# Optimization experiments

Hardware: AMD Instinct MI355X
Metric: run time of the kernel (lower is better)

The kernel has to match this reference:

```python
"""Four-layer hybrid decoder trunk (causal).

Even layers: RMSNorm -> one combined input projection whose columns are split between
  (A) a Griffin RG-LRU recurrent head group (16 block-diagonal heads, width D/2) and
  (B) a multi-scale causal pooling mixer (4 channel groups, windows 2/4/8/16, width D/2);
  their outputs are concatenated and passed through one output projection.
Odd layers: RMSNorm -> native sparse attention (compressed / selected top-k / sliding-window
  branches, each with its own K/V, merged by sigmoid gates), ALiBi distance penalty.
Every layer: RMSNorm -> squared-ReLU MLP (4*D) -> gated per-layer input embedding add.
Final RMSNorm.

Inputs: x (BATCH, SEQ, D_MODEL), p (DEPTH, BATCH, SEQ, 256), plus parameters.
Output: (BATCH, SEQ, D_MODEL).
"""
import jax, jax.numpy as jnp
from jax import lax
import numpy as np

D_MODEL = 2048
BATCH = 4
SEQ = 4096
DEPTH = 4

PLE_DIM = 256
D_FF = 4 * D_MODEL
EPS = 1e-6
NEG = -1e30
FORCE_BONUS = 1e6

LRU_WIDTH = D_MODEL // 2
LRU_HEADS = 16
LRU_HEAD_DIM = LRU_WIDTH // LRU_HEADS
CONV_WIDTH = 4
LRU_C = 8.0
POOL_WIDTH = D_MODEL // 2
POOL_WINDOWS = (2, 4, 8, 16)
POOL_GROUPS = len(POOL_WINDOWS)
POOL_GROUP_DIM = POOL_WIDTH // POOL_GROUPS
AB_IN = 2 * LRU_WIDTH + POOL_WIDTH
AB_MIX = LRU_WIDTH + POOL_WIDTH

N_HEADS = 16
HEAD_DIM = D_MODEL // N_HEADS
N_KV = 4
HPG = N_HEADS // N_KV
KV_WIDTH = N_KV * HEAD_DIM
CMP_LEN = 32
CMP_STRIDE = 16
CMP_HIDDEN = 512
SEL_LEN = 64
SEL_TOPN = 16
WINDOW = 512
N_BRANCH = 3
Q_BLOCK = 32
C_MIX = N_HEADS * HEAD_DIM
C_IN = C_MIX + 6 * KV_WIDTH + N_BRANCH * N_HEADS

N_EVEN = (DEPTH + 1) // 2
N_ODD = DEPTH // 2


def rmsnorm(x, g):
    xf = x.astype(jnp.float32)
    y = xf * lax.rsqrt(jnp.mean(xf * xf, axis=-1, keepdims=True) + EPS)
    return (y * g.astype(jnp.float32)).astype(x.dtype)


def alibi_slopes():
    h = jnp.arange(1, N_HEADS + 1, dtype=jnp.float32)
    return jnp.exp2(-8.0 * h / N_HEADS).reshape(N_KV, HPG)


def causal_conv(x, w, b):
    S = x.shape[1]
    xp = jnp.pad(x, ((0, 0), (CONV_WIDTH - 1, 0), (0, 0)))
    out = b
    for k in range(CONV_WIDTH):
        out = out + xp[:, k:k + S] * w[k]
    return out


def _lin_combine(c1, c2):
    a1, b1 = c1
    a2, b2 = c2
    return a1 * a2, a2 * b1 + b2


def rg_lru(x, w_r, b_r, w_i, b_i, lam):
    B, S, W = x.shape
    xf = x.astype(jnp.float32)
    xh = xf.reshape(B, S, LRU_HEADS, LRU_HEAD_DIM)
    r = jax.nn.sigmoid(jnp.einsum('bshi,hij->bshj', xh, w_r.astype(jnp.float32)).reshape(B, S, W) + b_r.astype(jnp.float32))
    i = jax.nn.sigmoid(jnp.einsum('bshi,hij->bshj', xh, w_i.astype(jnp.float32)).reshape(B, S, W) + b_i.astype(jnp.float32))
    log_a = -LRU_C * r * jax.nn.softplus(-lam.astype(jnp.float32))
    a = jnp.exp(log_a)
    bvals = jnp.sqrt(-jnp.expm1(2.0 * log_a)) * (i * xf)
    _, h = lax.associative_scan(_lin_combine, (a, bvals), axis=1)
    return h.astype(x.dtype)


def pool_mixer(u, w, scale):
    B, S, _ = u.shape
    ug = u.astype(jnp.float32).reshape(B, S, POOL_GROUPS, POOL_GROUP_DIM)
    cs = jnp.cumsum(ug, axis=1)
    t = jnp.arange(S)
    outs = []
    for g, win in enumerate(POOL_WINDOWS):
        c = cs[:, :, g]
        prev = jnp.pad(c, ((0, 0), (win, 0), (0, 0)))[:, :S]
        cnt = jnp.minimum(t + 1, win).astype(jnp.float32)[None, :, None]
        outs.append((c - prev) / cnt - ug[:, :, g])
    d = jnp.stack(outs, axis=2)
    y = jnp.einsum('bsgi,gij->bsgj', d, w.astype(jnp.float32)).reshape(B, S, POOL_WIDTH)
    return (y * scale.astype(jnp.float32)).astype(u.dtype)


def ab_mixer(hn, w_in, conv_w, conv_b, w_r, b_r, w_i, b_i, lam, pool_w, pool_scale, w_out):
    z = hn @ w_in
    xr, gate, u = jnp.split(z, [LRU_WIDTH, 2 * LRU_WIDTH], axis=-1)
    xr = causal_conv(xr, conv_w, conv_b)
    y_lru = rg_lru(xr, w_r, b_r, w_i, b_i, lam) * jax.nn.gelu(gate)
    y_pool = pool_mixer(u, pool_w, pool_scale)
    return jnp.concatenate([y_lru, y_pool], axis=-1) @ w_out


def compress(kv, pos, w1, w2):
    S = kv.shape[1]
    n_cmp = (S - CMP_LEN) // CMP_STRIDE + 1
    idx = jnp.arange(n_cmp)[:, None] * CMP_STRIDE + jnp.arange(CMP_LEN)[None, :]
    blocks = kv[:, idx] + pos[None, None, :, None, :]
    hid = jax.nn.gelu(jnp.einsum('bnlgd,ldf->bngf', blocks, w1))
    return jnp.einsum('bngf,fd->bngd', hid, w2)


def nsa_mixer(hn, w_in, pos_k, w1_k, w2_k, pos_v, w1_v, w2_v, w_out):
    B, S, _ = hn.shape
    z = hn @ w_in
    splits = np.cumsum([C_MIX] + [KV_WIDTH] * 6).tolist()
    q, kc, vc, ks, vs, kw, vw, gl = jnp.split(z, splits, axis=-1)
    q = q.reshape(B, S, N_KV, HPG, HEAD_DIM) * (HEAD_DIM ** -0.5)
    kv_shape = (B, S, N_KV, HEAD_DIM)
    kc, vc, ks, vs, kw, vw = [a.reshape(kv_shape) for a in (kc, vc, ks, vs, kw, vw)]
    gates = jax.nn.sigmoid(gl.astype(jnp.float32)).reshape(B, S, N_BRANCH, N_KV, HPG)

    k_cmp = compress(kc, pos_k, w1_k, w2_k).astype(jnp.float32)
    v_cmp = compress(vc, pos_v, w1_v, w2_v).astype(jnp.float32)
    n_cmp = k_cmp.shape[1]
    n_sel = S // SEL_LEN
    top_n = min(SEL_TOPN, n_sel)
    cmp_start = jnp.arange(n_cmp) * CMP_STRIDE
    cmp_end = cmp_start + CMP_LEN - 1
    sel_start = jnp.arange(n_sel) * SEL_LEN
    ov = ((cmp_start[:, None] < sel_start[None, :] + SEL_LEN) & (cmp_start[:, None] + CMP_LEN > sel_start[None, :])).astype(jnp.float32)
    ks_blocks = ks.reshape(B, n_sel, SEL_LEN, N_KV, HEAD_DIM).transpose(0, 3, 1, 2, 4)
    vs_blocks = vs.reshape(B, n_sel, SEL_LEN, N_KV, HEAD_DIM).transpose(0, 3, 1, 2, 4)
    kw_pad = jnp.pad(kw, ((0, 0), (WINDOW, 0), (0, 0), (0, 0)))
    vw_pad = jnp.pad(vw, ((0, 0), (WINDOW, 0), (0, 0), (0, 0)))
    slopes = alibi_slopes()
    n_qblk = S // Q_BLOCK
    q_blocks = q.reshape(B, n_qblk, Q_BLOCK, N_KV, HPG, HEAD_DIM).swapaxes(0, 1)
    g_blocks = gates.reshape(B, n_qblk, Q_BLOCK, N_BRANCH, N_KV, HPG).swapaxes(0, 1)
    bi = jnp.arange(B)[:, None, None, None]
    gi = jnp.arange(N_KV)[None, :, None, None]
    jj = jnp.arange(n_sel)

    def one_block(args):
        blk, qb, gb = args
        t0 = blk * Q_BLOCK
        t = t0 + jnp.arange(Q_BLOCK)
        qf = qb.astype(jnp.float32)
        dist_c = (t[:, None] - cmp_end[None, :]).astype(jnp.float32)
        valid_c = dist_c >= 0
        s_c = jnp.einsum('bqghd,bngd->bghqn', qf, k_cmp) - slopes[None, :, :, None, None] * dist_c
        s_c = jnp.where(valid_c, s_c, NEG)
        p_c = jnp.where(valid_c, jax.nn.softmax(s_c, axis=-1), 0.0)
        o_c = jnp.einsum('bghqn,bngd->bqghd', p_c, v_cmp)
        imp = jnp.einsum('bghqn,nm->bgqm', p_c, ov)
        cur = t // SEL_LEN
        forced = (jj[None, :] == 0) | (jj[None, :] == cur[:, None]) | (jj[None, :] == cur[:, None] - 1)
        causal_s = sel_start[None, :] <= t[:, None]
        imp = jnp.where(forced, imp + FORCE_BONUS, imp)
        imp = jnp.where(causal_s, imp, NEG)
        _, idx = lax.top_k(imp, top_n)
        k_g = ks_blocks[bi, gi, idx].astype(jnp.float32)
        v_g = vs_blocks[bi, gi, idx].astype(jnp.float32)
        pos = idx[..., None] * SEL_LEN + jnp.arange(SEL_LEN)
        dist_s = (t[None, None, :, None, None] - pos).astype(jnp.float32)[:, :, None]
        s_s = jnp.einsum('bqghd,bgqnkd->bghqnk', qf, k_g) - slopes[None, :, :, None, None, None] * dist_s
        s_s = jnp.where(dist_s >= 0, s_s, NEG).reshape(B, N_KV, HPG, Q_BLOCK, top_n * SEL_LEN)
        p_s = jax.nn.softmax(s_s, axis=-1).reshape(B, N_KV, HPG, Q_BLOCK, top_n, SEL_LEN)
        o_s = jnp.einsum('bghqnk,bgqnkd->bqghd', p_s, v_g)
        kwb = lax.dynamic_slice_in_dim(kw_pad, t0, WINDOW + Q_BLOCK, axis=1).astype(jnp.float32)
        vwb = lax.dynamic_slice_in_dim(vw_pad, t0, WINDOW + Q_BLOCK, axis=1).astype(jnp.float32)
        s_pos = t0 - WINDOW + jnp.arange(WINDOW + Q_BLOCK)
        dist_w = t[:, None] - s_pos[None, :]
        valid_w = (dist_w >= 0) & (dist_w < WINDOW) & (s_pos[None, :] >= 0)
        s_w = jnp.einsum('bqghd,bkgd->bghqk', qf, kwb) - slopes[None, :, :, None, None] * dist_w.astype(jnp.float32)
        p_w = jax.nn.softmax(jnp.where(valid_w, s_w, NEG), axis=-1)
        o_w = jnp.einsum('bghqk,bkgd->bqghd', p_w, vwb)
        o = gb[:, :, 0, :, :, None] * o_c + gb[:, :, 1, :, :, None] * o_s + gb[:, :, 2, :, :, None] * o_w
        return o.astype(hn.dtype)

    o = lax.map(one_block, (jnp.arange(n_qblk), q_blocks, g_blocks))
    o = o.swapaxes(0, 1).reshape(B, S, C_MIX)
    return o @ w_out


def setup_inputs(seed: int = 0) -> dict:
    key = jax.random.key(seed)
    keys = iter(jax.random.split(key, 48))

    def nrm(shape, scale):
        return jax.random.normal(next(keys), shape, jnp.float32) * scale

    def gain(shape):
        return 1.0 + nrm(shape, 0.05)

    u = jax.random.uniform(next(keys), (N_EVEN, LRU_WIDTH), jnp.float32, 0.9, 0.999)
    s = u ** (1.0 / LRU_C)
    lam = jnp.log(s) - jnp.log1p(-s)
    return {
        'x': nrm((BATCH, SEQ, D_MODEL), 1.0),
        'p': nrm((DEPTH, BATCH, SEQ, PLE_DIM), 1.0),
        'ln_mix_g': gain((DEPTH, D_MODEL)),
        'ab_w_in': nrm((N_EVEN, D_MODEL, AB_IN), D_MODEL ** -0.5),
        'ab_conv_w': nrm((N_EVEN, CONV_WIDTH, LRU_WIDTH), CONV_WIDTH ** -0.5),
        'ab_conv_b': nrm((N_EVEN, LRU_WIDTH), 0.01),
        'ab_w_rgate': nrm((N_EVEN, LRU_HEADS, LRU_HEAD_DIM, LRU_HEAD_DIM), LRU_HEAD_DIM ** -0.5),
        'ab_b_rgate': nrm((N_EVEN, LRU_WIDTH), 0.1),
        'ab_w_igate': nrm((N_EVEN, LRU_HEADS, LRU_HEAD_DIM, LRU_HEAD_DIM), LRU_HEAD_DIM ** -0.5),
        'ab_b_igate': nrm((N_EVEN, LRU_WIDTH), 0.1),
        'ab_lambda': lam,
        'ab_pool_w': nrm((N_EVEN, POOL_GROUPS, POOL_GROUP_DIM, POOL_GROUP_DIM), POOL_GROUP_DIM ** -0.5),
        'ab_pool_scale': gain((N_EVEN, POOL_WIDTH)),
        'ab_w_out': nrm((N_EVEN, AB_MIX, D_MODEL), AB_MIX ** -0.5),
        'c_w_in': nrm((N_ODD, D_MODEL, C_IN), D_MODEL ** -0.5),
        'c_cmp_pos_k': nrm((N_ODD, CMP_LEN, HEAD_DIM), 0.02),
        'c_cmp_w1_k': nrm((N_ODD, CMP_LEN, HEAD_DIM, CMP_HIDDEN), (CMP_LEN * HEAD_DIM) ** -0.5),
        'c_cmp_w2_k': nrm((N_ODD, CMP_HIDDEN, HEAD_DIM), CMP_HIDDEN ** -0.5),
        'c_cmp_pos_v': nrm((N_ODD, CMP_LEN, HEAD_DIM), 0.02),
        'c_cmp_w1_v': nrm((N_ODD, CMP_LEN, HEAD_DIM, CMP_HIDDEN), (CMP_LEN * HEAD_DIM) ** -0.5),
        'c_cmp_w2_v': nrm((N_ODD, CMP_HIDDEN, HEAD_DIM), CMP_HIDDEN ** -0.5),
        'c_w_out': nrm((N_ODD, C_MIX, D_MODEL), C_MIX ** -0.5),
        'ln_mlp_g': gain((DEPTH, D_MODEL)),
        'mlp_w_up': nrm((DEPTH, D_MODEL, D_FF), D_MODEL ** -0.5),
        'mlp_w_down': nrm((DEPTH, D_FF, D_MODEL), D_FF ** -0.5),
        'ln_ple_g': gain((DEPTH, D_MODEL)),
        'ple_w_gate': nrm((DEPTH, D_MODEL, D_MODEL), D_MODEL ** -0.5),
        'ple_w_proj': nrm((DEPTH, PLE_DIM, D_MODEL), PLE_DIM ** -0.5),
        'ln_final_g': gain((D_MODEL,)),
    }


def reference(x, p, ln_mix_g, ab_w_in, ab_conv_w, ab_conv_b, ab_w_rgate, ab_b_rgate, ab_w_igate, ab_b_igate, ab_lambda, ab_pool_w, ab_pool_scale, ab_w_out, c_w_in, c_cmp_pos_k, c_cmp_w1_k, c_cmp_w2_k, c_cmp_pos_v, c_cmp_w1_v, c_cmp_w2_v, c_w_out, ln_mlp_g, mlp_w_up, mlp_w_down, ln_ple_g, ple_w_gate, ple_w_proj, ln_final_g):
    h = x
    for i in range(DEPTH):
        j = i // 2
        hn = rmsnorm(h, ln_mix_g[i])
        if i % 2 == 0:
            h = h + ab_mixer(hn, ab_w_in[j], ab_conv_w[j], ab_conv_b[j], ab_w_rgate[j], ab_b_rgate[j], ab_w_igate[j], ab_b_igate[j], ab_lambda[j], ab_pool_w[j], ab_pool_scale[j], ab_w_out[j])
        else:
            h = h + nsa_mixer(hn, c_w_in[j], c_cmp_pos_k[j], c_cmp_w1_k[j], c_cmp_w2_k[j], c_cmp_pos_v[j], c_cmp_w1_v[j], c_cmp_w2_v[j], c_w_out[j])
        hn = rmsnorm(h, ln_mlp_g[i])
        h = h + jnp.square(jax.nn.relu(hn @ mlp_w_up[i])) @ mlp_w_down[i]
        gate = jax.nn.sigmoid(rmsnorm(h, ln_ple_g[i]) @ ple_w_gate[i])
        h = h + gate * (p[i] @ ple_w_proj[i])
    return rmsnorm(h, ln_final_g)
```

## Files before the change

kernel.hip:

```cpp
#include <hip/hip_runtime.h>
#include <hip/hip_cooperative_groups.h>
#include <cstdio>
namespace cg = cooperative_groups;

#ifndef REP_ATTN
#define REP_ATTN 1
#endif
#ifndef REP_LRU
#define REP_LRU 1
#endif
#ifndef REP_P0
#define REP_P0 1
#endif
#ifndef REP_UP
#define REP_UP 1
#endif
#ifndef MK_ONE_LAUNCH
#define MK_ONE_LAUNCH 1
#endif

#define LAS __attribute__((address_space(3)))
typedef unsigned short bf16_t;
typedef short bf16x8 __attribute__((ext_vector_type(8)));
typedef float f32x4 __attribute__((ext_vector_type(4)));
typedef float f32x2 __attribute__((ext_vector_type(2)));
typedef unsigned u32x4 __attribute__((ext_vector_type(4)));
typedef unsigned u32x2 __attribute__((ext_vector_type(2)));

constexpr int T_TOK = 16384, DM = 2048, SEQ = 4096, NB = 4, DFF = 8192, PLE = 256;
constexpr int AB_IN = 3072, C_IN = 5168, C_INP = 5376;
constexpr float EPSV = 1e-6f;
constexpr float LOG2E = 1.4426950408889634f;

__device__ __forceinline__ unsigned f2bf(float f) { unsigned u = __builtin_bit_cast(unsigned, f); return (u + 0x7fffu + ((u >> 16) & 1u)) >> 16; }
__device__ __forceinline__ unsigned pk2(float lo, float hi) { unsigned r; asm volatile("v_cvt_pk_bf16_f32 %0, %1, %2" : "=v"(r) : "v"(lo), "v"(hi)); return r; }
__device__ __forceinline__ float bf2f(unsigned short b) { return __builtin_bit_cast(float, ((unsigned)b) << 16); }
__device__ __forceinline__ float bflo(unsigned w) { return __builtin_bit_cast(float, w << 16); }
__device__ __forceinline__ float bfhi(unsigned w) { return __builtin_bit_cast(float, w & 0xffff0000u); }
__device__ __forceinline__ float shx(float v, int lane, int o) { return __builtin_bit_cast(float, __builtin_amdgcn_ds_bpermute((lane ^ o) << 2, __builtin_bit_cast(int, v))); }
__device__ __forceinline__ float wave_sum(float v, int lane) {
#pragma unroll
    for (int o = 1; o < 64; o <<= 1) v += shx(v, lane, o);
    return v;
}
__device__ __forceinline__ float sigmoidf_(float x) { return 1.0f / (1.0f + __expf(-x)); }
__device__ __forceinline__ float gelu_tanh(float x) {
    const float u = 0.7978845608028654f * (x + 0.044715f * x * x * x);
    const float e = __expf(2.0f * u);
    const float th = 1.0f - 2.0f / (e + 1.0f);
    return 0.5f * x * (1.0f + th);
}

__device__ __forceinline__ unsigned char* opqp(unsigned char* p) { asm volatile("" : "+s"(p)); return p; }
__device__ __forceinline__ int opq(int v) { asm volatile("" : "+s"(v)); return v; }
__device__ __forceinline__ int opaque_tid() { int t = threadIdx.x; asm volatile("" : "+v"(t)); return t; }
namespace pg8 {
constexpr int BM = 256, BK = 64, HALF = 128, HTB = HALF * BK * 2, STAGE_BYTES = 8 * HTB, NXCD = 8, WGM = 8;
__host__ __device__ __forceinline__ int lds_byte(int r, int c) { const int st = (r >> 4) * 2 + (c >> 5), rr = r & 15, cc = c & 31, ob = rr * 64 + cc * 2; return st * 1024 + (ob ^ (((ob >> 9) & 1) << 5)); }
__host__ __device__ __forceinline__ void stage_rc(int b, int& R, int& C) { const int st = b / 1024, sb = b % 1024, swz = sb ^ (((sb >> 9) & 1) << 5); R = (st >> 1) * 16 + swz / 64; C = (st & 1) * 32 + (swz % 64) / 2; }
__host__ __device__ __forceinline__ int perm32(int rho) { const int n = rho >> 4, i = rho & 15; return 8 * (i >> 2) + 4 * n + (i & 3); }

struct Unit { int pm, pn; };
struct Gemm { const bf16_t* A; const bf16_t* Bt; int M, N, K, lda, ldb; };

struct StaticOrder {
    int nM, nN, nwg, G, c;
    __device__ void init(int M, int N, int G_, int c_) { nM = M / BM; nN = N / BM; nwg = nM * nN; G = G_; c = c_; }
    __device__ bool next(int i, Unit& u) const {
        const long L = (long)i * G + c; if (L >= nwg || c < 0) return false;
        int wgid = (int)L; { const int q = nwg / NXCD, r = nwg % NXCD, xcd = wgid % NXCD, off = wgid / NXCD; wgid = (xcd < r ? xcd * (q + 1) : r * (q + 1) + (xcd - r) * q) + off; }
        const int nig = WGM * nN, gid = wgid / nig, fm = gid * WGM, gsz = (nM - fm) < WGM ? (nM - fm) : WGM;
        u.pm = fm + ((wgid % nig) % gsz); u.pn = (wgid % nig) / gsz; return true;
    }
};

template <class Epi, class Sched>
__device__ __forceinline__ void gemm_phase(LAS unsigned char* lds, const Gemm g, const Sched& S, const Epi& E) {
    const int tid = opaque_tid(), wid = __builtin_amdgcn_readfirstlane(tid >> 6), lane = tid & 63, wr = wid >> 2, wc = wid & 3, fr = lane & 15, fq = lane >> 4;
    const int K = g.K, nt = K / BK;
    unsigned voffA[2], voffB[2];
#pragma unroll
    for (int i = 0; i < 2; ++i) { int R, C; stage_rc(tid * 16 + i * 8192, R, C); const int Rb = Epi::PERM ? ((R & ~31) + perm32(R & 31)) : R;
        voffA[i] = (unsigned)(R * g.lda + C) * 2u; voffB[i] = (unsigned)(Rb * g.ldb + C) * 2u; }
    const size_t kstep = (size_t)(BK * 2);
    const size_t hstepA = (size_t)HALF * g.lda * 2, hstepB = (size_t)HALF * g.ldb * 2;
    const size_t tstepA = 2 * hstepA, tstepB = 2 * hstepB;
    const unsigned ldsw = (unsigned)wid * 1024u;
    const int aoff = lds_byte(wr * 64 + fr, fq * 8), boff = lds_byte(wc * 32 + fr, fq * 8);
#define PG8_SA(b, h) (((b) * 2 + (h)) * HTB)
#define PG8_SB(b, h) ((4 + (b) * 2 + (h)) * HTB)
#define PG8_STAGE(bufoff, gbase, voff) do { _Pragma("unroll") for (int _i = 0; _i < 2; ++_i) \
        __builtin_amdgcn_global_load_lds((const unsigned*)((const char*)(gbase) + (voff)[_i]), (LAS unsigned*)(lds + (bufoff) + ldsw + _i * 8192), 16, 0, 0); } while (0)
#define PG8_LDA(dst, b, h) do { _Pragma("unroll") for (int m = 0; m < 4; ++m) _Pragma("unroll") for (int k = 0; k < 2; ++k) dst[m][k] = *(const LAS bf16x8*)(lds + PG8_SA(b, h) + aoff + m * 2048 + k * 1024); } while (0)
#define PG8_LDB(dst, b, h) do { _Pragma("unroll") for (int n = 0; n < 2; ++n) _Pragma("unroll") for (int k = 0; k < 2; ++k) dst[n][k] = *(const LAS bf16x8*)(lds + PG8_SB(b, h) + boff + n * 2048 + k * 1024); } while (0)
#define PG8_MMA(ai, bj, At, Bt) do { __builtin_amdgcn_s_setprio(1); _Pragma("unroll") for (int m = 0; m < 4; ++m) _Pragma("unroll") for (int n = 0; n < 2; ++n) _Pragma("unroll") for (int k = 0; k < 2; ++k) \
        acc[ai][bj][m][n] = __builtin_amdgcn_mfma_f32_16x16x32_bf16(Bt[n][k], At[m][k], acc[ai][bj][m][n], 0, 0, 0); __builtin_amdgcn_s_setprio(0); } while (0)
#define PG8_WAIT_V(n) asm volatile("s_waitcnt vmcnt(" #n ")" ::: "memory")
#define PG8_WAIT_L(n) asm volatile("s_waitcnt lgkmcnt(" #n ")" ::: "memory")
#define PG8_BAR __builtin_amdgcn_s_barrier()
#define PG8_SCHED __builtin_amdgcn_sched_barrier(0)
    Unit cur, nxt; int ui = 0;
    if (!S.next(0, cur)) return;
    f32x4 acc[2][2][4][2];
#pragma unroll
    for (int a = 0; a < 2; ++a)
#pragma unroll
        for (int b = 0; b < 2; ++b)
#pragma unroll
            for (int m = 0; m < 4; ++m)
#pragma unroll
                for (int n = 0; n < 2; ++n) acc[a][b][m][n] = (f32x4){0.f, 0.f, 0.f, 0.f};
    bf16x8 At[4][2], B0[2][2], B1[2][2];
    const char* cA = (const char*)g.A + (size_t)cur.pm * tstepA; const char* cB = (const char*)g.Bt + (size_t)cur.pn * tstepB;
    PG8_STAGE(PG8_SB(0, 0), cB, voffB); PG8_STAGE(PG8_SB(0, 1), cB + hstepB, voffB); PG8_STAGE(PG8_SA(0, 0), cA, voffA); PG8_STAGE(PG8_SA(0, 1), cA + hstepA, voffA);
    if (wr == 1) PG8_BAR;
    PG8_WAIT_V(2); PG8_BAR;
    PG8_STAGE(PG8_SB(1, 0), cB + kstep, voffB); PG8_STAGE(PG8_SA(1, 0), cA + kstep, voffA); PG8_STAGE(PG8_SB(1, 1), cB + hstepB + kstep, voffB);
    PG8_WAIT_V(6); PG8_BAR;
    for (;;) {
        const bool has_next = S.next(ui + 1, nxt);
        const char* nA = has_next ? (const char*)g.A + (size_t)nxt.pm * tstepA : cA; const char* nB = has_next ? (const char*)g.Bt + (size_t)nxt.pn * tstepB : cB;
        for (int t = 0; t < nt; t += 2) {
            const bool last = (t == nt - 2);
            const char* a1 = cA + (size_t)(t + 1) * kstep;
            const char* a2 = last ? nA : cA + (size_t)(t + 2) * kstep; const char* b2 = last ? nB : cB + (size_t)(t + 2) * kstep;
            const char* a3 = a2 + kstep; const char* b3 = b2 + kstep;
            PG8_LDB(B0, 0, 0); PG8_LDB(B1, 0, 1); PG8_SCHED; PG8_LDA(At, 0, 0); PG8_STAGE(PG8_SA(1, 1), a1 + hstepA, voffA);
            PG8_WAIT_V(8); PG8_WAIT_L(0); PG8_BAR; PG8_MMA(0, 0, At, B0); PG8_MMA(0, 1, At, B1); PG8_BAR; PG8_SCHED;
            PG8_LDA(At, 0, 1); PG8_STAGE(PG8_SB(0, 0), b2, voffB); PG8_STAGE(PG8_SB(0, 1), b2 + hstepB, voffB); PG8_STAGE(PG8_SA(0, 0), a2, voffA);
            PG8_WAIT_V(8); PG8_WAIT_L(0); PG8_BAR; PG8_MMA(1, 0, At, B0); PG8_MMA(1, 1, At, B1); PG8_BAR; PG8_SCHED;
            PG8_LDB(B0, 1, 0); PG8_LDB(B1, 1, 1); PG8_SCHED; PG8_LDA(At, 1, 0); PG8_STAGE(PG8_SA(0, 1), a2 + hstepA, voffA);
            PG8_WAIT_V(8); PG8_WAIT_L(0); PG8_BAR; PG8_MMA(0, 0, At, B0); PG8_MMA(0, 1, At, B1); PG8_BAR; PG8_SCHED;
            PG8_LDA(At, 1, 1); PG8_STAGE(PG8_SB(1, 0), b3, voffB); PG8_STAGE(PG8_SB(1, 1), b3 + hstepB, voffB); PG8_STAGE(PG8_SA(1, 0), a3, voffA);
            PG8_WAIT_V(8); PG8_WAIT_L(0); PG8_BAR; PG8_MMA(1, 0, At, B0); PG8_MMA(1, 1, At, B1); PG8_BAR; PG8_SCHED;
        }
        if (wr == 0) PG8_BAR;
        { const int tl = opaque_tid() & 63; E(acc, cur, wr, wc, tl & 15, tl >> 4); }
        if (!has_next) break;
#pragma unroll
        for (int a = 0; a < 2; ++a)
#pragma unroll
            for (int b = 0; b < 2; ++b)
#pragma unroll
                for (int m = 0; m < 4; ++m)
#pragma unroll
                    for (int n = 0; n < 2; ++n) acc[a][b][m][n] = (f32x4){0.f, 0.f, 0.f, 0.f};
        cur = nxt; cA = nA; cB = nB; ++ui;
        if (wr == 1) PG8_BAR;
    }
    PG8_WAIT_V(0);
    PG8_BAR;
#undef PG8_SA
#undef PG8_SB
#undef PG8_STAGE
#undef PG8_LDA
#undef PG8_LDB
#undef PG8_MMA
#undef PG8_WAIT_V
#undef PG8_WAIT_L
#undef PG8_BAR
#undef PG8_SCHED
}
}
using pg8::Unit; using pg8::HALF; using pg8::BM;


#define XB_TMO      128
#define XB_XCNT(j)  (256  + 64 * (j))
#define XB_XSUB(j)  (1280 + 64 * (j))
#define XB_XGEN(j)  (2304 + 64 * (j))
#define XB_TOP      3328
#define XB_TOPGEN   3392
#define XCD_BAR_WORDS 3456
#define XB_SPIN_CAP (1u << 18)
__device__ __forceinline__ unsigned xb_ld(unsigned* p)              { return __hip_atomic_load(p, __ATOMIC_RELAXED, __HIP_MEMORY_SCOPE_AGENT); }
__device__ __forceinline__ unsigned xb_add(unsigned* p, unsigned v) { return __hip_atomic_fetch_add(p, v, __ATOMIC_RELAXED, __HIP_MEMORY_SCOPE_AGENT); }
__device__ __forceinline__ unsigned xb_xcc_id() { return (unsigned)__builtin_amdgcn_s_getreg((3 << 11) | 20) & 0xFu; }
#define XB_SPIN(cond, bar) do { unsigned _sp = 0; while (cond) { __builtin_amdgcn_s_sleep(1); \
    if ((++_sp & 255u) == 0u) { if (xb_ld(&(bar)[XB_TMO])) break; if (_sp > XB_SPIN_CAP) { atomicAdd(&(bar)[XB_TMO], 1u); break; } } } } while (0)
struct XcdBarrier { unsigned* bar; unsigned x; volatile LAS unsigned* st; };
__device__ __forceinline__ XcdBarrier xcd_barrier_post(unsigned* bar, volatile LAS unsigned* st) {
    XcdBarrier b; b.bar = bar; b.x = xb_xcc_id(); b.st = st;
    if (threadIdx.x == 0) (void)xb_add(&bar[XB_XCNT(b.x)], 1u);
    return b;
}
__device__ __forceinline__ void xcd_barrier_complete(unsigned* bar, unsigned x, unsigned& nloc, unsigned& nx) {
    const unsigned G = gridDim.x * gridDim.y * gridDim.z;
    unsigned sum, cnt, mine, sp = 0u;
    for (;;) {
        sum = 0u; cnt = 0u; mine = 0u;
#pragma unroll
        for (unsigned j = 0; j < 16; ++j) { const unsigned c = xb_ld(&bar[XB_XCNT(j)]); sum += c; cnt += (c > 0u) ? 1u : 0u; mine = (j == x) ? c : mine; }
        if (sum == G) break;
        __builtin_amdgcn_s_sleep(1);
        if ((++sp & 255u) == 0u) { if (xb_ld(&bar[XB_TMO])) break; if (sp > XB_SPIN_CAP) { atomicAdd(&bar[XB_TMO], 1u); break; } }
    }
    nloc = mine > 0u ? mine : 1u; nx = cnt > 0u ? cnt : 1u;
}
__device__ __forceinline__ void xcd_barrier(const XcdBarrier& b) {
    asm volatile("s_waitcnt vmcnt(0)" ::: "memory");
    __syncthreads();
    if (threadIdx.x == 0) {
        unsigned* bar = b.bar;
        __builtin_amdgcn_s_waitcnt(0);
        unsigned nloc = b.st[0], nx = b.st[1];
        if (nloc == 0u) { xcd_barrier_complete(bar, b.x, nloc, nx); b.st[0] = nloc; b.st[1] = nx; }
        const unsigned old = xb_add(&bar[XB_XSUB(b.x)], 1u);
        const unsigned gen = old / nloc;
        if (old + 1u == (gen + 1u) * nloc) {
            __builtin_amdgcn_fence(__ATOMIC_RELEASE, "agent");
            asm volatile("s_waitcnt vmcnt(0)" ::: "memory");
            const unsigned og = xb_add(&bar[XB_TOP], 1u);
            const unsigned tg = og / nx;
            if (og + 1u == (tg + 1u) * nx) xb_add(&bar[XB_TOPGEN], 1u);
            else XB_SPIN(xb_ld(&bar[XB_TOPGEN]) == tg, bar);
            __builtin_amdgcn_fence(__ATOMIC_ACQUIRE, "agent");
            xb_add(&bar[XB_XGEN(b.x)], 1u);
            asm volatile("s_waitcnt vmcnt(0)" ::: "memory");
        } else {
            XB_SPIN(xb_ld(&bar[XB_XGEN(b.x)]) == gen, bar);
            __builtin_amdgcn_fence(__ATOMIC_ACQUIRE, "agent");
            asm volatile("s_waitcnt vmcnt(0)" ::: "memory");
        }
    }
    __syncthreads();
}

template <int ACT  > struct EpiBf16 {
    static constexpr bool PERM = true;
    bf16_t* O; int ldc; const float* bias;
    __device__ __forceinline__ void operator()(const f32x4 (&acc)[2][2][4][2], const Unit& u, int wr, int wc, int fr, int fq) const {
        const int row0 = u.pm * BM + wr * 64 + fr, col0 = u.pn * BM + wc * 32 + 8 * fq;
        f32x4 bv[2][2];
#pragma unroll
        for (int bj = 0; bj < 2; ++bj)
#pragma unroll
            for (int n = 0; n < 2; ++n) bv[bj][n] = (ACT == 2) ? *(const f32x4*)(bias + col0 + bj * HALF + 4 * n) : (f32x4){0.f, 0.f, 0.f, 0.f};
#pragma unroll
        for (int ai = 0; ai < 2; ++ai)
#pragma unroll
            for (int m = 0; m < 4; ++m) { bf16_t* rowp = O + (size_t)(row0 + ai * HALF + m * 16) * ldc + col0;
#pragma unroll
                for (int bj = 0; bj < 2; ++bj) { f32x4 v0 = acc[ai][bj][m][0] + bv[bj][0], v1 = acc[ai][bj][m][1] + bv[bj][1];
                    if (ACT == 1) {
#pragma unroll
                        for (int j = 0; j < 4; ++j) { const float a = fmaxf(v0[j], 0.f), b = fmaxf(v1[j], 0.f); v0[j] = a * a; v1[j] = b * b; } }
                    if (ACT == 2) {
#pragma unroll
                        for (int j = 0; j < 4; ++j) { v0[j] = gelu_tanh(v0[j]); v1[j] = gelu_tanh(v1[j]); } }
                    u32x4 w; w.x = pk2(v0[0], v0[1]); w.y = pk2(v0[2], v0[3]); w.z = pk2(v1[0], v1[1]); w.w = pk2(v1[2], v1[3]);
                    *(u32x4*)(rowp + bj * HALF) = w; } }
    }
};
template <int MODE> struct EpiF32 {
    static constexpr bool PERM = false;
    const float* base; float* out; const float* pp; int ldc;
    __device__ __forceinline__ void operator()(const f32x4 (&acc)[2][2][4][2], const Unit& u, int wr, int wc, int fr, int fq) const {
        const int row0 = u.pm * BM + wr * 64 + fr, col0 = u.pn * BM + wc * 32 + 4 * fq;
#pragma unroll
        for (int ai = 0; ai < 2; ++ai)
#pragma unroll
            for (int m = 0; m < 4; ++m) { const size_t off = (size_t)(row0 + ai * HALF + m * 16) * ldc + col0;
#pragma unroll
                for (int bj = 0; bj < 2; ++bj)
#pragma unroll
                    for (int n = 0; n < 2; ++n) { const size_t o2 = off + bj * HALF + n * 16; f32x4 a = acc[ai][bj][m][n];
                        if (MODE == 0) { a = a + *(const f32x4*)(base + o2); }
                        if (MODE == 1) { const f32x4 b = *(const f32x4*)(base + o2), p = *(const f32x4*)(pp + o2);
#pragma unroll
                            for (int j = 0; j < 4; ++j) a[j] = b[j] + sigmoidf_(a[j]) * p[j]; }
                        *(f32x4*)(out + o2) = a; }
                asm volatile("" ::: "memory"); }
    }
};
struct EpiNsa {
    static constexpr bool PERM = true;
    bf16_t *Q, *KC, *VC, *KS, *VST, *KW, *VWT; float* GL;
    __device__ __forceinline__ void operator()(const f32x4 (&acc)[2][2][4][2], const Unit& u, int wr, int wc, int fr, int fq) const {
        const int row0 = u.pm * BM + wr * 64 + fr; const int pn = u.pn;
#pragma unroll
        for (int ai = 0; ai < 2; ++ai)
#pragma unroll
            for (int m = 0; m < 4; ++m) { const int row = row0 + ai * HALF + m * 16; const int b = row >> 12, s = row & 4095;
#pragma unroll
                for (int bj = 0; bj < 2; ++bj) { const f32x4 v0 = acc[ai][bj][m][0], v1 = acc[ai][bj][m][1];
                    const int cl = bj * HALF + wc * 32 + 8 * fq;
                    if (pn < 8) { u32x4 w; w.x = pk2(v0[0], v0[1]); w.y = pk2(v0[2], v0[3]); w.z = pk2(v1[0], v1[1]); w.w = pk2(v1[2], v1[3]);
                        *(u32x4*)(Q + (size_t)row * 2048 + pn * 256 + cl) = w; }
                    else if (pn < 20) { const int k = (pn - 8) >> 1; const int c = ((pn - 8) & 1) * 256 + cl; const int g = c >> 7, d = c & 127;
                        if (k == 3 || k == 5) { bf16_t* dst = (k == 3 ? VST : VWT) + ((size_t)((b * 4 + g) * 128 + d)) * 4096 + s;
#pragma unroll
                            for (int j = 0; j < 4; ++j) { dst[(size_t)j * 4096] = (bf16_t)f2bf(v0[j]); dst[(size_t)(4 + j) * 4096] = (bf16_t)f2bf(v1[j]); } }
                        else { bf16_t* dst = (k == 0 ? KC : k == 1 ? VC : k == 2 ? KS : KW) + ((size_t)((b * 4 + g) * 4096 + s)) * 128 + d;
                            u32x4 w; w.x = pk2(v0[0], v0[1]); w.y = pk2(v0[2], v0[3]); w.z = pk2(v1[0], v1[1]); w.w = pk2(v1[2], v1[3]);
                            *(u32x4*)dst = w; } }
                    else { if (cl < 48) { float* dst = GL + (size_t)row * 48 + cl;
                            f32x4 a, c2;
#pragma unroll
                            for (int j = 0; j < 4; ++j) { a[j] = sigmoidf_(v0[j]); c2[j] = sigmoidf_(v1[j]); }
                            *(f32x4*)dst = a; *(f32x4*)(dst + 4) = c2; } } } }
    }
};
template <int TR> struct EpiCmp2 {
    static constexpr bool PERM = true;
    bf16_t* O;
    __device__ __forceinline__ void operator()(const f32x4 (&acc)[2][2][4][2], const Unit& u, int wr, int wc, int fr, int fq) const {
        const int row0 = u.pm * BM + wr * 64 + fr; const int cl = wc * 32 + 8 * fq;
#pragma unroll
        for (int ai = 0; ai < 2; ++ai)
#pragma unroll
            for (int m = 0; m < 4; ++m) { const int row = row0 + ai * HALF + m * 16; const f32x4 v0 = acc[ai][0][m][0], v1 = acc[ai][0][m][1];
                if (TR == 0) { u32x4 w; w.x = pk2(v0[0], v0[1]); w.y = pk2(v0[2], v0[3]); w.z = pk2(v1[0], v1[1]); w.w = pk2(v1[2], v1[3]);
                    *(u32x4*)(O + (size_t)row * 128 + cl) = w; }
                else { bf16_t* dst = O + ((size_t)((row >> 8) * 128 + cl)) * 256 + (row & 255);
#pragma unroll
                    for (int j = 0; j < 4; ++j) { dst[(size_t)j * 256] = (bf16_t)f2bf(v0[j]); dst[(size_t)(4 + j) * 256] = (bf16_t)f2bf(v1[j]); } } }
    }
};

constexpr size_t al256(size_t x) { return (x + 255) & ~(size_t)255; }
constexpr size_t SZ_WIN = (size_t)AB_IN * DM * 2, SZ_SQ = (size_t)DM * DM * 2, SZ_CIN = (size_t)C_INP * DM * 2, SZ_W1 = (size_t)512 * 4096 * 2, SZ_W2 = (size_t)256 * 512 * 2;
constexpr size_t SZ_UP = (size_t)DFF * DM * 2, SZ_WP = (size_t)DM * PLE * 2, SZ_WRI = (size_t)16 * 64 * 64 * 2, SZ_POOLT = (size_t)4 * 256 * 256 * 2, SZ_WU = (size_t)DM * 1024 * 2;
constexpr size_t WS_WIN = 0;
constexpr size_t WS_WOUT = WS_WIN + 2 * SZ_WIN;
constexpr size_t WS_CIN = WS_WOUT + 2 * SZ_SQ;
constexpr size_t WS_COUT = WS_CIN + 2 * SZ_CIN;
constexpr size_t WS_W1K = WS_COUT + 2 * SZ_SQ;
constexpr size_t WS_W1V = WS_W1K + 2 * SZ_W1;
constexpr size_t WS_W2K = WS_W1V + 2 * SZ_W1;
constexpr size_t WS_W2V = WS_W2K + 2 * SZ_W2;
constexpr size_t WS_WUP = WS_W2V + 2 * SZ_W2;
constexpr size_t WS_WDN = WS_WUP + 4 * SZ_UP;
constexpr size_t WS_WG = WS_WDN + 4 * SZ_UP;
constexpr size_t WS_WP = WS_WG + 4 * SZ_SQ;
constexpr size_t WS_WR = WS_WP + 4 * SZ_WP;
constexpr size_t WS_WI = WS_WR + 2 * SZ_WRI;
constexpr size_t WS_POOLT = WS_WI + 2 * SZ_WRI;
constexpr size_t WS_WU = WS_POOLT + 2 * SZ_POOLT;
constexpr size_t WS_PB = WS_WU + 2 * SZ_WU;
constexpr size_t WS_POSB = WS_PB + (size_t)4 * T_TOK * PLE * 2;
constexpr size_t WS_XN = WS_POSB + 8192;
constexpr size_t WS_YB = WS_XN + (size_t)T_TOK * DM * 2;
constexpr size_t WS_Z = WS_YB + (size_t)T_TOK * DM * 2;
constexpr size_t SZ_KV = (size_t)16 * 4096 * 128 * 2;
constexpr size_t Z_Q = 0, Z_KC = (size_t)T_TOK * DM * 2, Z_VC = Z_KC + SZ_KV, Z_KS = Z_VC + SZ_KV, Z_VST = Z_KS + SZ_KV, Z_KW = Z_VST + SZ_KV, Z_VWT = Z_KW + SZ_KV;
constexpr size_t Z_GL = Z_VWT + SZ_KV, Z_HIDK = Z_GL + (size_t)T_TOK * 48 * 4, Z_HIDV = Z_HIDK + (size_t)4096 * 512 * 2, Z_KCMP = Z_HIDV + (size_t)4096 * 512 * 2, Z_VCMPT = Z_KCMP + (size_t)4096 * 128 * 2;
constexpr size_t WS_BAR = WS_Z + (size_t)T_TOK * DFF * 2;
constexpr size_t WS_END = WS_BAR + XCD_BAR_WORDS * 4 + 256;
static_assert(Z_VCMPT + 4096 * 128 * 2 <= (size_t)T_TOK * DFF * 2, "z region");
static_assert(WS_END <= (size_t)1 << 30, "workspace");
constexpr int LDS_BYTES = pg8::STAGE_BYTES + 64;

struct Args { const float* in[29]; float* out; unsigned char* ws; int lo, hi, one, pad; };

__device__ __forceinline__ void titem_load(float (&v)[32], const float* W, int N, int ldw, int item, int lane) {
    const int nblk = (N + 31) / 32, kb = item / nblk, nb = item % nblk, k0 = 64 * kb, n0 = 32 * nb;
    const int nn = n0 + (lane & 31); const bool ok = nn < N;
    const float* p = W + (size_t)(k0 + (lane >> 5)) * ldw + nn;
#pragma unroll
    for (int i = 0; i < 32; ++i) v[i] = ok ? p[(size_t)(2 * i) * ldw] : 0.f;
}
__device__ __forceinline__ void titem_store(const float (&v)[32], int N, bf16_t* WT, int ldt, LAS float* scr, int item, int lane) {
    const int nblk = (N + 31) / 32, kb = item / nblk, nb = item % nblk, k0 = 64 * kb, n0 = 32 * nb;
#pragma unroll
    for (int i = 0; i < 32; ++i) scr[(2 * i + (lane >> 5)) * 33 + (lane & 31)] = v[i];
    asm volatile("s_waitcnt lgkmcnt(0)" ::: "memory");
    const int c = lane & 7;
#pragma unroll
    for (int j = 0; j < 4; ++j) { const int n = (lane >> 3) + 8 * j; const LAS float* s = scr + (8 * c) * 33 + n;
        u32x4 o; o.x = pk2(s[0 * 33], s[1 * 33]); o.y = pk2(s[2 * 33], s[3 * 33]); o.z = pk2(s[4 * 33], s[5 * 33]); o.w = pk2(s[6 * 33], s[7 * 33]);
        if (n0 + n < N) *(u32x4*)(WT + (size_t)(n0 + n) * ldt + k0 + 8 * c) = o; }
    asm volatile("s_waitcnt lgkmcnt(0)" ::: "memory");
}
__device__ __forceinline__ void conv_mat(const float* W, int K, int N, int ldw, bf16_t* WT, int ldt, LAS float* scr, int gw, int NGW, int lane, int& rot) {
    const int nitems = (K / 64) * ((N + 31) / 32);
    int it = gw - rot; if (it < 0) it += NGW;
    rot = (rot + nitems) % NGW;
    if (it >= nitems) return;
    float va[32], vb[32];
    titem_load(va, W, N, ldw, it, lane);
    for (;;) {
        const int n1 = it + NGW; if (n1 < nitems) titem_load(vb, W, N, ldw, n1, lane);
        titem_store(va, N, WT, ldt, scr, it, lane);
        if (n1 >= nitems) break;
        const int n2 = n1 + NGW; if (n2 < nitems) titem_load(va, W, N, ldw, n2, lane);
        titem_store(vb, N, WT, ldt, scr, n1, lane);
        if (n2 >= nitems) break;
        it = n2;
    }
}
__device__ __forceinline__ void conv_plain(const float* src, int rows, int ncols, int lds_, bf16_t* dst, int ldd, int gt, int NGT) {
    const int cpr = ncols / 8; const long total = (long)rows * cpr;
    for (long i = gt; i < total; i += NGT) { const int r = (int)(i / cpr), c = (int)(i % cpr) * 8;
        const f32x4 a = *(const f32x4*)(src + (size_t)r * lds_ + c), b = *(const f32x4*)(src + (size_t)r * lds_ + c + 4);
        u32x4 o; o.x = f2bf(a[0]) | (f2bf(a[1]) << 16); o.y = f2bf(a[2]) | (f2bf(a[3]) << 16); o.z = f2bf(b[0]) | (f2bf(b[1]) << 16); o.w = f2bf(b[2]) | (f2bf(b[3]) << 16);
        *(u32x4*)(dst + (size_t)r * ldd + c) = o; }
}
__device__ __forceinline__ void zero_fill16(unsigned char* p, size_t bytes, int gt, int NGT) {
    const u32x4 z = (u32x4){0u, 0u, 0u, 0u};
    for (size_t i = (size_t)gt * 16; i < bytes; i += (size_t)NGT * 16) *(u32x4*)(p + i) = z;
}

template <bool F32OUT>
__device__ __forceinline__ void rmsnorm_rows(const float* X, const float* g, bf16_t* O, float* OF, int bx, int NGW) {
    asm volatile("" ::: "memory"); const int tid = opaque_tid(), lane = tid & 63; const int gw = opq(bx) * 8 + __builtin_amdgcn_readfirstlane(tid >> 6);
    f32x4 gv[8];
#pragma unroll
    for (int j = 0; j < 8; ++j) gv[j] = *(const f32x4*)(g + (lane + 64 * j) * 4);
    for (int r = gw; r < T_TOK; r += NGW) {
        const float* xr = X + (size_t)r * DM; f32x4 v[8]; float s = 0.f;
#pragma unroll
        for (int j = 0; j < 8; ++j) { v[j] = *(const f32x4*)(xr + (lane + 64 * j) * 4); s += (v[j][0] * v[j][0] + v[j][1] * v[j][1]) + (v[j][2] * v[j][2] + v[j][3] * v[j][3]); }
        const float rstd = rsqrtf(wave_sum(s, lane) * (1.f / DM) + EPSV);
#pragma unroll
        for (int j = 0; j < 8; ++j) { const f32x4 y = v[j] * rstd * gv[j];
            if (F32OUT) *(f32x4*)(OF + (size_t)r * DM + (lane + 64 * j) * 4) = y;
            else { u32x2 w; w.x = pk2(y[0], y[1]); w.y = pk2(y[2], y[3]); *(u32x2*)(O + (size_t)r * DM + (lane + 64 * j) * 4) = w; } }
    }
}

__device__ __forceinline__ void lru_item(LAS unsigned char* lds, int item, const bf16_t* ZE, const float* conv_w, const float* conv_b,
                                         const bf16_t* WrT, const bf16_t* WiT, const float* b_r, const float* b_i, const float* lam, bf16_t* YB) {
    const int tid = opaque_tid(), w = __builtin_amdgcn_readfirstlane(tid >> 6), lane = tid & 63, fr = lane & 15, fq = lane >> 4;
    const int b = item >> 6, hh = (item >> 2) & 15, qq = item & 3;
    LAS unsigned char* XC = lds;
    LAS float* SEGA = (LAS float*)(lds + 36864);
    LAS float* SEGB = SEGA + 1024;
    LAS float* HIN = SEGB + 1024;
    const int co = tid & 7, tr = tid >> 3;
    float cw[4][8], cb[8];
#pragma unroll
    for (int k = 0; k < 4; ++k)
#pragma unroll
        for (int e = 0; e < 8; ++e) cw[k][e] = conv_w[k * 1024 + hh * 64 + co * 8 + e];
#pragma unroll
    for (int e = 0; e < 8; ++e) cb[e] = conv_b[hh * 64 + co * 8 + e];
    bf16x8 wrf[2], wif[2];
#pragma unroll
    for (int kk = 0; kk < 2; ++kk) { wrf[kk] = *(const bf16x8*)(WrT + ((size_t)hh * 64 + qq * 16 + fr) * 64 + kk * 32 + fq * 8); wif[kk] = *(const bf16x8*)(WiT + ((size_t)hh * 64 + qq * 16 + fr) * 64 + kk * 32 + fq * 8); }
    const int ch = hh * 64 + qq * 16 + fr;
    const float br = b_r[ch], bi = b_i[ch];
    const float lm = lam[ch]; float sp8; { const float e = __expf(-lm); const float ser = e * (1.f - e * (0.5f - e * (0.33333333f - e * 0.25f)));
        sp8 = 8.0f * ((-lm > 20.f) ? -lm : (e < 0.03f ? ser : __logf(1.0f + e))); }
    float carry = 0.f;
    const bf16_t* zb = ZE + (size_t)b * SEQ * AB_IN;
    for (int sc = 0; sc < 16; ++sc) {
        const int t0 = sc * 256;
        {
            float xin[7][8];
#pragma unroll
            for (int r = 0; r < 7; ++r) { const int t = t0 + tr * 4 - 3 + r;
                if (t >= 0) { const u32x4 v = *(const u32x4*)(zb + (size_t)t * AB_IN + hh * 64 + co * 8);
                    xin[r][0] = bflo(v.x); xin[r][1] = bfhi(v.x); xin[r][2] = bflo(v.y); xin[r][3] = bfhi(v.y); xin[r][4] = bflo(v.z); xin[r][5] = bfhi(v.z); xin[r][6] = bflo(v.w); xin[r][7] = bfhi(v.w); }
                else {
#pragma unroll
                    for (int e = 0; e < 8; ++e) xin[r][e] = 0.f; } }
#pragma unroll
            for (int q = 0; q < 4; ++q) { float o[8];
#pragma unroll
                for (int e = 0; e < 8; ++e) o[e] = cb[e] + cw[0][e] * xin[q][e] + cw[1][e] * xin[q + 1][e] + cw[2][e] * xin[q + 2][e] + cw[3][e] * xin[q + 3][e];
                u32x4 wv; wv.x = pk2(o[0], o[1]); wv.y = pk2(o[2], o[3]); wv.z = pk2(o[4], o[5]); wv.w = pk2(o[6], o[7]);
                *(LAS u32x4*)(XC + (tr * 4 + q) * 144 + co * 16) = wv; }
        }
        __syncthreads();
        float av[2][4], bv[2][4];
#pragma unroll
        for (int ml = 0; ml < 2; ++ml) { const int mt = w * 2 + ml;
            f32x4 ar = (f32x4){0.f, 0.f, 0.f, 0.f}, ai = ar;
#pragma unroll
            for (int kk = 0; kk < 2; ++kk) { const bf16x8 xa = *(const LAS bf16x8*)(XC + (mt * 16 + fr) * 144 + kk * 64 + fq * 16);
                ar = __builtin_amdgcn_mfma_f32_16x16x32_bf16(xa, wrf[kk], ar, 0, 0, 0); ai = __builtin_amdgcn_mfma_f32_16x16x32_bf16(xa, wif[kk], ai, 0, 0, 0); }
            float A = 1.f, Bc = 0.f;
#pragma unroll
            for (int r = 0; r < 4; ++r) { const int tok = mt * 16 + fq * 4 + r;
                const float xcv = bf2f(*(const LAS unsigned short*)(XC + tok * 144 + (qq * 16 + fr) * 2));
                const float rg = sigmoidf_(ar[r] + br), ig = sigmoidf_(ai[r] + bi);
                const float la = -rg * sp8; const float a = __expf(la); const float x2 = 2.f * la; const float em = (x2 > -0.3f) ? -x2 * (1.f + x2 * 0.5f * (1.f + x2 * 0.33333333f * (1.f + x2 * 0.25f * (1.f + x2 * 0.2f * (1.f + x2 * 0.16666667f))))) : 1.f - __expf(x2);
                const float mult = sqrtf(fmaxf(em, 0.f));
                av[ml][r] = a; bv[ml][r] = mult * ig * xcv;
                Bc = a * Bc + bv[ml][r]; A = A * a; }
            const int sg = mt * 4 + fq; SEGA[sg * 16 + fr] = A; SEGB[sg * 16 + fr] = Bc; }
        __syncthreads();
        if (w == 0 && lane < 16) { float h = carry;
#pragma unroll 8
            for (int sg = 0; sg < 64; ++sg) { HIN[sg * 16 + lane] = h; h = SEGA[sg * 16 + lane] * h + SEGB[sg * 16 + lane]; }
            carry = h; }
        __syncthreads();
#pragma unroll
        for (int ml = 0; ml < 2; ++ml) { const int mt = w * 2 + ml; float h = HIN[(mt * 4 + fq) * 16 + fr];
#pragma unroll
            for (int r = 0; r < 4; ++r) { const int t = t0 + mt * 16 + fq * 4 + r; h = av[ml][r] * h + bv[ml][r];
                const float gt = bf2f(zb[(size_t)t * AB_IN + 1024 + ch]);
                YB[((size_t)b * SEQ + t) * DM + ch] = (bf16_t)f2bf(h * gelu_tanh(gt)); } }
    }
    __syncthreads();
}
__device__ __forceinline__ void pool_item(int item, const bf16_t* ZE, const float* scale, bf16_t* YB) {
    const int tid = opaque_tid(), b = item >> 6, tch = item & 63, co = tid & 127, seg = tid >> 7;
    const int win = 2 << (co >> 5);
    float sc[8];
#pragma unroll
    for (int e = 0; e < 8; ++e) sc[e] = scale[co * 8 + e];
    const bf16_t* zb = ZE + (size_t)b * SEQ * AB_IN + 2048 + co * 8;
    const int ts = tch * 64 + seg * 16;
    float sum[8];
#pragma unroll
    for (int e = 0; e < 8; ++e) sum[e] = 0.f;
    for (int s = ts - win + 1; s < ts; ++s) if (s >= 0) { const u32x4 v = *(const u32x4*)(zb + (size_t)s * AB_IN);
        sum[0] += bflo(v.x); sum[1] += bfhi(v.x); sum[2] += bflo(v.y); sum[3] += bfhi(v.y); sum[4] += bflo(v.z); sum[5] += bfhi(v.z); sum[6] += bflo(v.w); sum[7] += bfhi(v.w); }
    for (int t = ts; t < ts + 16; ++t) {
        const u32x4 v = *(const u32x4*)(zb + (size_t)t * AB_IN);
        float x[8] = {bflo(v.x), bfhi(v.x), bflo(v.y), bfhi(v.y), bflo(v.z), bfhi(v.z), bflo(v.w), bfhi(v.w)};
        const float inv = 1.0f / (float)((t + 1) < win ? (t + 1) : win);
        float o[8];
#pragma unroll
        for (int e = 0; e < 8; ++e) { sum[e] += x[e]; o[e] = (sum[e] * inv - x[e]) * sc[e]; }
        u32x4 wv; wv.x = pk2(o[0], o[1]); wv.y = pk2(o[2], o[3]); wv.z = pk2(o[4], o[5]); wv.w = pk2(o[6], o[7]);
        *(u32x4*)(YB + ((size_t)b * SEQ + t) * DM + 1024 + co * 8) = wv;
        const int so = t - win + 1;
        if (so >= 0) { const u32x4 q = *(const u32x4*)(zb + (size_t)so * AB_IN);
            sum[0] -= bflo(q.x); sum[1] -= bfhi(q.x); sum[2] -= bflo(q.y); sum[3] -= bfhi(q.y); sum[4] -= bflo(q.z); sum[5] -= bfhi(q.z); sum[6] -= bflo(q.w); sum[7] -= bfhi(q.w); }
    }
}

constexpr int KT_PITCH = 272, VT_PITCH = 144;
constexpr int AL_KT = 0, AL_VT = 64 * KT_PITCH, AL_IMPA = 36864, AL_IMPB = AL_IMPA + 64 * 65 * 4, AL_SEL = AL_IMPB + 64 * 65 * 4, AL_UNI = AL_SEL + 512;
constexpr float QSCALE2 = 0.08838834764831845f * LOG2E;
constexpr float NEGB = -1e30f;

struct StageRegs { u32x4 k[2], v[2]; };
__device__ __forceinline__ void stage_load(StageRegs& R, const bf16_t* kbase, const bf16_t* vbase, int vpitch, int tid) {
    const int kr = tid >> 3, kc = tid & 7, vr = tid >> 2, vc = tid & 3;
    R.k[0] = *(const u32x4*)(kbase + kr * 128 + kc * 8); R.k[1] = *(const u32x4*)(kbase + kr * 128 + 64 + kc * 8);
    R.v[0] = *(const u32x4*)(vbase + (size_t)vr * vpitch + vc * 8); R.v[1] = *(const u32x4*)(vbase + (size_t)vr * vpitch + 32 + vc * 8);
}
__device__ __forceinline__ void stage_store(const StageRegs& R, LAS unsigned char* lds, int tid) {
    const int kr = tid >> 3, kc = tid & 7, vr = tid >> 2, vc = tid & 3;
    *(LAS u32x4*)(lds + AL_KT + kr * KT_PITCH + kc * 16) = R.k[0]; *(LAS u32x4*)(lds + AL_KT + kr * KT_PITCH + 128 + kc * 16) = R.k[1];
    *(LAS u32x4*)(lds + AL_VT + vr * VT_PITCH + vc * 16) = R.v[0]; *(LAS u32x4*)(lds + AL_VT + vr * VT_PITCH + 64 + vc * 16) = R.v[1];
}
template <int MODE>
__device__ __forceinline__ void attn_tile(LAS unsigned char* lds, const bf16x8 (&qf)[2][4], f32x4 (&O)[2][8], float (&m)[2], float (&l)[2], const int (&tpos)[2], float slope2,
                                          int kp0, int kstride, const bool (&selbit)[2], int fr, int fq, int wv, int tile64, int lane) {
    f32x4 s[2][4];
#pragma unroll
    for (int ci = 0; ci < 2; ++ci)
#pragma unroll
        for (int k4 = 0; k4 < 4; ++k4) s[ci][k4] = (f32x4){0.f, 0.f, 0.f, 0.f};
#pragma unroll
    for (int k4 = 0; k4 < 4; ++k4)
#pragma unroll
        for (int kk = 0; kk < 4; ++kk) { const bf16x8 kf = *(const LAS bf16x8*)(lds + AL_KT + (k4 * 16 + fr) * KT_PITCH + kk * 64 + fq * 16);
            s[0][k4] = __builtin_amdgcn_mfma_f32_16x16x32_bf16(kf, qf[0][kk], s[0][k4], 0, 0, 0);
            s[1][k4] = __builtin_amdgcn_mfma_f32_16x16x32_bf16(kf, qf[1][kk], s[1][k4], 0, 0, 0); }
#pragma unroll
    for (int ci = 0; ci < 2; ++ci) {
        float mx = NEGB;
#pragma unroll
        for (int k4 = 0; k4 < 4; ++k4)
#pragma unroll
            for (int j = 0; j < 4; ++j) { const int kidx = k4 * 16 + fq * 4 + j; const int dist = tpos[ci] - (kp0 + kstride * kidx);
                bool ok = dist >= 0; if (MODE == 3) ok = ok && dist < 512; if (MODE == 2) ok = ok && selbit[ci];
                const float sv = ok ? (s[ci][k4][j] * QSCALE2 - slope2 * (float)dist) : 2.0f * NEGB;
                s[ci][k4][j] = sv; mx = fmaxf(mx, sv); }
        if (MODE != 1) {
            mx = fmaxf(mx, shx(mx, lane, 16)); mx = fmaxf(mx, shx(mx, lane, 32));
            const float mn = fmaxf(m[ci], mx); const float alpha = exp2f(m[ci] - mn); m[ci] = mn;
            float ps = 0.f;
#pragma unroll
            for (int k4 = 0; k4 < 4; ++k4)
#pragma unroll
                for (int j = 0; j < 4; ++j) { const float p = exp2f(s[ci][k4][j] - mn); s[ci][k4][j] = p; ps += p; }
            l[ci] = l[ci] * alpha + ps;
            if (MODE != 0) {
#pragma unroll
                for (int dt = 0; dt < 8; ++dt) O[ci][dt] = O[ci][dt] * alpha; }
        } else {
#pragma unroll
            for (int k4 = 0; k4 < 4; ++k4) {
#pragma unroll
                for (int j = 0; j < 4; ++j) s[ci][k4][j] = exp2f(s[ci][k4][j] - m[ci]) * l[ci];
                float a = (s[ci][k4][0] + s[ci][k4][1]) + (s[ci][k4][2] + s[ci][k4][3]); float b3 = s[ci][k4][3];
                a += shx(a, lane, 1); a += shx(a, lane, 2); b3 += shx(b3, lane, 1); b3 += shx(b3, lane, 2);
                if ((fr & 3) == 0) { const int tl = wv * 8 + ci * 4 + (fr >> 2); const int ms = tile64 * 16 + k4 * 4 + fq;
                    ((LAS float*)(lds + AL_IMPA))[tl * 65 + ms] = a; ((LAS float*)(lds + AL_IMPB))[tl * 65 + ms + 1] = b3; } }
        }
    }
    if (MODE != 0) {
#pragma unroll
        for (int ks = 0; ks < 2; ++ks) {
            bf16x8 pf[2];
#pragma unroll
            for (int ci = 0; ci < 2; ++ci) { u32x4 w; w.x = pk2(s[ci][2 * ks][0], s[ci][2 * ks][1]); w.y = pk2(s[ci][2 * ks][2], s[ci][2 * ks][3]); w.z = pk2(s[ci][2 * ks + 1][0], s[ci][2 * ks + 1][1]); w.w = pk2(s[ci][2 * ks + 1][2], s[ci][2 * ks + 1][3]);
                pf[ci] = __builtin_bit_cast(bf16x8, w); }
#pragma unroll
            for (int dt = 0; dt < 8; ++dt) { const LAS unsigned char* vp = lds + AL_VT + (dt * 16 + fr) * VT_PITCH + (ks * 32 + fq * 4) * 2;
                const u32x2 lo = *(const LAS u32x2*)vp, hi = *(const LAS u32x2*)(vp + 32);
                const bf16x8 vf = __builtin_bit_cast(bf16x8, (u32x4){lo.x, lo.y, hi.x, hi.y});
                O[0][dt] = __builtin_amdgcn_mfma_f32_16x16x32_bf16(vf, pf[0], O[0][dt], 0, 0, 0);
                O[1][dt] = __builtin_amdgcn_mfma_f32_16x16x32_bf16(vf, pf[1], O[1][dt], 0, 0, 0); }
        }
    }
}

__device__ __forceinline__ void nsa_item(LAS unsigned char* lds, int b, int g, int tq, const bf16_t* Q, const bf16_t* KS, const bf16_t* VST, const bf16_t* KW, const bf16_t* VWT,
                                         const bf16_t* KCMP, const bf16_t* VCMPT, const float* GL, bf16_t* YB) {
    const int tid = opaque_tid(), wv = __builtin_amdgcn_readfirstlane(tid >> 6), lane = tid & 63, fr = lane & 15, fq = lane >> 4;
    const int t0 = tq * 64, bg = b * 4 + g, head = g * 4 + (fr & 3);
    LAS float* IMPA = (LAS float*)(lds + AL_IMPA);
    LAS unsigned long long* SEL = (LAS unsigned long long*)(lds + AL_SEL);
    LAS unsigned long long* UNI = (LAS unsigned long long*)(lds + AL_UNI);
    __syncthreads();
    for (int i = tid; i < 2 * 64 * 65; i += 512) IMPA[i] = 0.f;
    int tpos[2]; bf16x8 qf[2][4];
#pragma unroll
    for (int ci = 0; ci < 2; ++ci) { tpos[ci] = t0 + wv * 8 + ci * 4 + (fr >> 2);
        const bf16_t* qp = Q + ((size_t)(b * SEQ + tpos[ci])) * DM + head * 128 + fq * 8;
#pragma unroll
        for (int kk = 0; kk < 4; ++kk) qf[ci][kk] = *(const bf16x8*)(qp + kk * 32);
    }
    const float slope2 = exp2f(-0.5f * (float)(head + 1)) * LOG2E;
    f32x4 O[2][8]; float m[2], l[2]; bool selbit[2] = {true, true};
#pragma unroll
    for (int ci = 0; ci < 2; ++ci)
#pragma unroll
        for (int dt = 0; dt < 8; ++dt) { O[ci][dt] = (f32x4){0.f, 0.f, 0.f, 0.f}; }
    StageRegs R;
    const int ncmp = ((t0 + 32) >> 4) + 1, nct = (ncmp + 63) >> 6;
    const bf16_t* kcb = KCMP + (size_t)bg * 256 * 128; const bf16_t* vcb = VCMPT + (size_t)bg * 128 * 256;
    m[0] = m[1] = NEGB; l[0] = l[1] = 0.f;
    stage_load(R, kcb, vcb, 256, tid);
    for (int ct = 0; ct < nct; ++ct) {
        __syncthreads(); stage_store(R, lds, tid); __syncthreads();
        if (ct + 1 < nct) stage_load(R, kcb + (size_t)(ct + 1) * 64 * 128, vcb + (ct + 1) * 64, 256, tid);
        attn_tile<0>(lds, qf, O, m, l, tpos, slope2, 16 * (ct * 64) + 31, 16, selbit, fr, fq, wv, ct, lane);
    }
#pragma unroll
    for (int ci = 0; ci < 2; ++ci) { float lt = l[ci]; lt += shx(lt, lane, 16); lt += shx(lt, lane, 32); l[ci] = lt > 0.f ? 1.0f / lt : 0.f; }
    stage_load(R, kcb, vcb, 256, tid);
    for (int ct = 0; ct < nct; ++ct) {
        __syncthreads(); stage_store(R, lds, tid); __syncthreads();
        if (ct + 1 < nct) stage_load(R, kcb + (size_t)(ct + 1) * 64 * 128, vcb + (ct + 1) * 64, 256, tid);
        attn_tile<1>(lds, qf, O, m, l, tpos, slope2, 16 * (ct * 64) + 31, 16, selbit, fr, fq, wv, ct, lane);
    }
#pragma unroll
    for (int ci = 0; ci < 2; ++ci) { const float gc = GL[((size_t)(b * SEQ + tpos[ci])) * 48 + head];
        bf16_t* op = YB + ((size_t)(b * SEQ + tpos[ci])) * DM + head * 128 + fq * 4;
#pragma unroll
        for (int dt = 0; dt < 8; ++dt) { const f32x4 o = O[ci][dt] * gc; u32x2 w; w.x = pk2(o[0], o[1]); w.y = pk2(o[2], o[3]); *(u32x2*)(op + dt * 16) = w; O[ci][dt] = (f32x4){0.f, 0.f, 0.f, 0.f}; } }
    __syncthreads();
    {
        const int cur = tq; unsigned long long wun = 0ull;
#pragma unroll 1
        for (int tk = 0; tk < 8; ++tk) { const int tl = wv * 8 + tk;
            float v = IMPA[tl * 65 + lane] + IMPA[64 * 65 + tl * 65 + lane];
            if (lane == 0 || lane == cur || lane == cur - 1) v += 1e6f;
            if (lane > cur) v = NEGB;
            int rank = 0; const int vi = __builtin_bit_cast(int, v);
#pragma unroll
            for (int mm = 0; mm < 64; ++mm) { const float vm = __builtin_bit_cast(float, __builtin_amdgcn_readlane(vi, mm)); rank += ((vm > v) || (vm == v && mm < lane)) ? 1 : 0; }
            const unsigned long long mk = __ballot(rank < 16 && lane <= cur);
            wun |= mk;
            if (lane == 0) SEL[tl] = mk; }
        if (lane == 0) UNI[wv] = wun;
    }
    __syncthreads();
    unsigned long long selm[2], wun, bun = 0ull;
#pragma unroll
    for (int ci = 0; ci < 2; ++ci) selm[ci] = SEL[wv * 8 + ci * 4 + (fr >> 2)];
    wun = UNI[wv];
#pragma unroll
    for (int i = 0; i < 8; ++i) bun |= UNI[i];
    { const unsigned lo = __builtin_amdgcn_readfirstlane((unsigned)bun), hi = __builtin_amdgcn_readfirstlane((unsigned)(bun >> 32)); bun = ((unsigned long long)hi << 32) | lo;
      const unsigned lo2 = __builtin_amdgcn_readfirstlane((unsigned)wun), hi2 = __builtin_amdgcn_readfirstlane((unsigned)(wun >> 32)); wun = ((unsigned long long)hi2 << 32) | lo2; }
    const bf16_t* ksb = KS + (size_t)bg * SEQ * 128; const bf16_t* vsb = VST + (size_t)bg * 128 * SEQ;
    m[0] = m[1] = NEGB; l[0] = l[1] = 0.f;
    {
        unsigned long long rem = bun; int j = __builtin_ctzll(rem); rem &= rem - 1;
        stage_load(R, ksb + (size_t)j * 64 * 128, vsb + j * 64, SEQ, tid);
        for (;;) {
            __syncthreads(); stage_store(R, lds, tid); __syncthreads();
            const int jn = rem ? __builtin_ctzll(rem) : -1; if (jn >= 0) { rem &= rem - 1; stage_load(R, ksb + (size_t)jn * 64 * 128, vsb + jn * 64, SEQ, tid); }
            if ((wun >> j) & 1ull) { selbit[0] = (selm[0] >> j) & 1ull; selbit[1] = (selm[1] >> j) & 1ull;
                attn_tile<2>(lds, qf, O, m, l, tpos, slope2, j * 64, 1, selbit, fr, fq, wv, 0, lane); }
            if (jn < 0) break; j = jn;
        }
    }
#pragma unroll
    for (int ci = 0; ci < 2; ++ci) { float lt = l[ci]; lt += shx(lt, lane, 16); lt += shx(lt, lane, 32); const float gs = GL[((size_t)(b * SEQ + tpos[ci])) * 48 + 16 + head]; const float sc = lt > 0.f ? gs / lt : 0.f;
        bf16_t* op = YB + ((size_t)(b * SEQ + tpos[ci])) * DM + head * 128 + fq * 4;
#pragma unroll
        for (int dt = 0; dt < 8; ++dt) { const f32x4 o = O[ci][dt] * sc; const u32x2 pv = *(const u32x2*)(op + dt * 16); u32x2 w; w.x = pk2(bflo(pv.x) + o[0], bfhi(pv.x) + o[1]); w.y = pk2(bflo(pv.y) + o[2], bfhi(pv.y) + o[3]); *(u32x2*)(op + dt * 16) = w; O[ci][dt] = (f32x4){0.f, 0.f, 0.f, 0.f}; } }
    const bf16_t* kwb = KW + (size_t)bg * SEQ * 128; const bf16_t* vwb = VWT + (size_t)bg * 128 * SEQ;
    m[0] = m[1] = NEGB; l[0] = l[1] = 0.f; selbit[0] = selbit[1] = true;
    {
        const int j0 = tq >= 8 ? tq - 8 : 0;
        stage_load(R, kwb + (size_t)j0 * 64 * 128, vwb + j0 * 64, SEQ, tid);
        for (int j = j0; j <= tq; ++j) {
            __syncthreads(); stage_store(R, lds, tid); __syncthreads();
            if (j < tq) stage_load(R, kwb + (size_t)(j + 1) * 64 * 128, vwb + (j + 1) * 64, SEQ, tid);
            attn_tile<3>(lds, qf, O, m, l, tpos, slope2, j * 64, 1, selbit, fr, fq, wv, 0, lane);
        }
    }
#pragma unroll
    for (int ci = 0; ci < 2; ++ci) { float lt = l[ci]; lt += shx(lt, lane, 16); lt += shx(lt, lane, 32); const float gwv = GL[((size_t)(b * SEQ + tpos[ci])) * 48 + 32 + head]; const float sc = lt > 0.f ? gwv / lt : 0.f;
        bf16_t* op = YB + ((size_t)(b * SEQ + tpos[ci])) * DM + head * 128 + fq * 4;
#pragma unroll
        for (int dt = 0; dt < 8; ++dt) { const f32x4 o = O[ci][dt] * sc; const u32x2 pv = *(const u32x2*)(op + dt * 16); u32x2 w; w.x = pk2(bflo(pv.x) + o[0], bfhi(pv.x) + o[1]); w.y = pk2(bflo(pv.y) + o[2], bfhi(pv.y) + o[3]); *(u32x2*)(op + dt * 16) = w; } }
}

__global__ void __launch_bounds__(512) fwd_kernel(Args a) {
    extern __shared__ __attribute__((aligned(16))) unsigned char lds_raw[];
    LAS unsigned char* lds = (LAS unsigned char*)lds_raw;
    const int G = gridDim.x, bx = blockIdx.x;
    const int NGW = G * 8, NGT = G * 512;
#define GW() (opq(bx) * 8 + __builtin_amdgcn_readfirstlane(opaque_tid() >> 6))
    unsigned char* ws = a.ws;
    int ph = 0;
    { volatile LAS unsigned* MISC = (volatile LAS unsigned*)(lds + pg8::STAGE_BYTES); if (threadIdx.x < 16) MISC[threadIdx.x] = 0u; }
    __syncthreads();
    (void)xcd_barrier_post((unsigned*)(ws + WS_BAR), (volatile LAS unsigned*)(lds + pg8::STAGE_BYTES));
#ifndef ONLY
#define ONLY -1
#endif
#define EN(id) (ONLY < 0 || ONLY == (id))
#define ON() (ph >= a.lo && ph < a.hi)
#define SEAM() do { ++ph; if (a.one) { if (ph == 1) cg::this_grid().sync(); else { XcdBarrier bar; bar.bar = (unsigned*)(opqp(ws) + WS_BAR); bar.x = xb_xcc_id(); bar.st = (volatile LAS unsigned*)(lds + pg8::STAGE_BYTES); xcd_barrier(bar); } } } while (0)

    bf16_t* XN = (bf16_t*)(ws + WS_XN); bf16_t* YB = (bf16_t*)(ws + WS_YB); unsigned char* Z = ws + WS_Z;
    float* posb = (float*)(ws + WS_POSB);

    if (EN(0) && ON())
#pragma unroll 1
    for (int rp0 = 0; rp0 < REP_P0; ++rp0) {
        const int tid = opaque_tid(), lane = tid & 63, wave = __builtin_amdgcn_readfirstlane(tid >> 6), gw = bx * 8 + wave, gt = bx * 512 + tid;
        LAS float* scr = (LAS float*)(lds + wave * 8448);
        int rot = 0;
        for (int i = 0; i < 4; ++i) {
            conv_mat(a.in[23] + (size_t)i * DM * DFF, DM, DFF, DFF, (bf16_t*)(ws + WS_WUP + i * SZ_UP), DM, scr, gw, NGW, lane, rot);
            conv_mat(a.in[24] + (size_t)i * DFF * DM, DFF, DM, DM, (bf16_t*)(ws + WS_WDN + i * SZ_UP), DFF, scr, gw, NGW, lane, rot);
            conv_mat(a.in[26] + (size_t)i * DM * DM, DM, DM, DM, (bf16_t*)(ws + WS_WG + i * SZ_SQ), DM, scr, gw, NGW, lane, rot);
            conv_mat(a.in[27] + (size_t)i * PLE * DM, PLE, DM, DM, (bf16_t*)(ws + WS_WP + i * SZ_WP), PLE, scr, gw, NGW, lane, rot);
        }
        for (int j = 0; j < 2; ++j) {
            conv_mat(a.in[3] + (size_t)j * DM * AB_IN, DM, 2048, AB_IN, (bf16_t*)(ws + WS_WIN + j * SZ_WIN), DM, scr, gw, NGW, lane, rot);
            conv_mat(a.in[13] + (size_t)j * DM * DM, DM, DM, DM, (bf16_t*)(ws + WS_WOUT + j * SZ_SQ), DM, scr, gw, NGW, lane, rot);
            conv_mat(a.in[14] + (size_t)j * DM * C_IN, DM, C_IN, C_IN, (bf16_t*)(ws + WS_CIN + j * SZ_CIN), DM, scr, gw, NGW, lane, rot);
            conv_mat(a.in[21] + (size_t)j * DM * DM, DM, DM, DM, (bf16_t*)(ws + WS_COUT + j * SZ_SQ), DM, scr, gw, NGW, lane, rot);
            conv_mat(a.in[16] + (size_t)j * 4096 * 512, 4096, 512, 512, (bf16_t*)(ws + WS_W1K + j * SZ_W1), 4096, scr, gw, NGW, lane, rot);
            conv_mat(a.in[19] + (size_t)j * 4096 * 512, 4096, 512, 512, (bf16_t*)(ws + WS_W1V + j * SZ_W1), 4096, scr, gw, NGW, lane, rot);
            conv_mat(a.in[17] + (size_t)j * 512 * 128, 512, 128, 128, (bf16_t*)(ws + WS_W2K + j * SZ_W2), 512, scr, gw, NGW, lane, rot);
            conv_mat(a.in[20] + (size_t)j * 512 * 128, 512, 128, 128, (bf16_t*)(ws + WS_W2V + j * SZ_W2), 512, scr, gw, NGW, lane, rot);
            for (int h = 0; h < 16; ++h) {
                conv_mat(a.in[6] + ((size_t)j * 16 + h) * 4096, 64, 64, 64, (bf16_t*)(ws + WS_WR + j * SZ_WRI) + h * 4096, 64, scr, gw, NGW, lane, rot);
                conv_mat(a.in[8] + ((size_t)j * 16 + h) * 4096, 64, 64, 64, (bf16_t*)(ws + WS_WI + j * SZ_WRI) + h * 4096, 64, scr, gw, NGW, lane, rot);
            }
            for (int gI = 0; gI < 4; ++gI)
                conv_mat(a.in[11] + ((size_t)j * 4 + gI) * 65536, 256, 256, 256, (bf16_t*)(ws + WS_POOLT + j * SZ_POOLT) + gI * 65536, 256, scr, gw, NGW, lane, rot);
            conv_plain(a.in[3] + (size_t)j * DM * AB_IN + 2048, DM, 1024, AB_IN, (bf16_t*)(ws + WS_WU + j * SZ_WU), 1024, gt, NGT);
            zero_fill16(ws + WS_CIN + j * SZ_CIN + (size_t)C_IN * DM * 2, (size_t)(C_INP - C_IN) * DM * 2, gt, NGT);
            zero_fill16(ws + WS_W2K + j * SZ_W2 + (size_t)128 * 512 * 2, (size_t)128 * 512 * 2, gt, NGT);
            zero_fill16(ws + WS_W2V + j * SZ_W2 + (size_t)128 * 512 * 2, (size_t)128 * 512 * 2, gt, NGT);
        }
        conv_plain(a.in[1], 4 * T_TOK, PLE, PLE, (bf16_t*)(ws + WS_PB), PLE, gt, NGT);
        __syncthreads();
        for (int it = gw; it < 4 * 8; it += NGW) { const int q = it >> 3, fc = it & 7, j = q >> 1;
            const float* pos = a.in[(q & 1) ? 18 : 15] + (size_t)j * 4096; const float* w1 = a.in[(q & 1) ? 19 : 16] + (size_t)j * 4096 * 512 + fc * 64 + lane;
            float acc0 = 0.f, acc1 = 0.f, acc2 = 0.f, acc3 = 0.f;
            for (int k = 0; k < 4096; k += 4) { acc0 += pos[k] * w1[(size_t)k * 512]; acc1 += pos[k + 1] * w1[(size_t)(k + 1) * 512]; acc2 += pos[k + 2] * w1[(size_t)(k + 2) * 512]; acc3 += pos[k + 3] * w1[(size_t)(k + 3) * 512]; }
            posb[q * 512 + fc * 64 + lane] = (acc0 + acc1) + (acc2 + acc3); }
    }
    SEAM();
    if (EN(1) && ON()) {
        if (bx < 64) { const int j = bx >> 5, gI = (bx >> 3) & 3, pn = bx & 7;
            pg8::Gemm gm{(const bf16_t*)(ws + WS_POOLT + j * SZ_POOLT) + gI * 65536, (const bf16_t*)(ws + WS_WU + j * SZ_WU) + gI * 256, 256, 2048, 256, 256, 1024};
            pg8::StaticOrder S; S.init(256, 2048, G, pn);
            EpiBf16<0> E{(bf16_t*)(ws + WS_WIN + j * SZ_WIN) + (size_t)(2048 + gI * 256) * DM, DM, nullptr};
            pg8::gemm_phase(lds, gm, S, E); }
    }
#pragma unroll 1
    for (int layer = 0; layer < 4; ++layer) {
        const int j = layer >> 1; const bool even = (layer & 1) == 0;
        unsigned char* wsl = opqp(ws); unsigned char* Zl = wsl + WS_Z; bf16_t* XNl = (bf16_t*)(wsl + WS_XN); bf16_t* YBl = (bf16_t*)(wsl + WS_YB); float* posbl = (float*)(wsl + WS_POSB);
        const float* hin = (layer == 0) ? a.in[0] : a.out;
        if (EN(2) && ON()) rmsnorm_rows<false>(hin, a.in[2] + layer * DM, XNl, nullptr, bx, NGW);
        SEAM();
        if (EN(3) && ON()) {
            if (even) { pg8::Gemm gm{XNl, (const bf16_t*)(wsl + WS_WIN + j * SZ_WIN), T_TOK, AB_IN, DM, DM, DM};
                pg8::StaticOrder S; S.init(T_TOK, AB_IN, opq(G), opq(bx)); EpiBf16<0> E{(bf16_t*)Zl, AB_IN, nullptr}; pg8::gemm_phase(lds, gm, S, E); }
            else { pg8::Gemm gm{XNl, (const bf16_t*)(wsl + WS_CIN + j * SZ_CIN), T_TOK, C_INP, DM, DM, DM};
                pg8::StaticOrder S; S.init(T_TOK, C_INP, opq(G), opq(bx));
                EpiNsa E{(bf16_t*)(Zl + Z_Q), (bf16_t*)(Zl + Z_KC), (bf16_t*)(Zl + Z_VC), (bf16_t*)(Zl + Z_KS), (bf16_t*)(Zl + Z_VST), (bf16_t*)(Zl + Z_KW), (bf16_t*)(Zl + Z_VWT), (float*)(Zl + Z_GL)};
                pg8::gemm_phase(lds, gm, S, E); }
        }
        SEAM();
        if (even) {
            if (EN(4) && ON()) {
#ifndef NO_LRU
#pragma unroll 1
                for (int rp = 0; rp < REP_LRU; ++rp)
                for (int it = opq(bx); it < 256; it += G)
                    lru_item(lds, it, (const bf16_t*)Zl, a.in[4] + (size_t)j * 4096, a.in[5] + j * 1024, (const bf16_t*)(wsl + WS_WR + j * SZ_WRI), (const bf16_t*)(wsl + WS_WI + j * SZ_WRI),
                             a.in[7] + j * 1024, a.in[9] + j * 1024, a.in[10] + j * 1024, YBl);
#endif
                for (int it = opq(bx); it < 256; it += G) pool_item(it, (const bf16_t*)Zl, a.in[12] + j * 1024, YBl);
            }
            SEAM();
        } else {
            if (EN(5) && ON()) {
                if (bx < 64) { const int kv = bx >> 5;
                    pg8::Gemm gm{(const bf16_t*)(Zl + (kv ? Z_VC : Z_KC)), (const bf16_t*)(wsl + (kv ? WS_W1V : WS_W1K) + j * SZ_W1), 4096, 512, 4096, 2048, 4096};
                    pg8::StaticOrder S; S.init(4096, 512, opq(G), opq(bx) & 31);
                    EpiBf16<2> E{(bf16_t*)(Zl + (kv ? Z_HIDV : Z_HIDK)), 512, posbl + (j * 2 + kv) * 512}; pg8::gemm_phase(lds, gm, S, E); }
            }
            SEAM();
            if (EN(6) && ON()) {
                if (bx < 16) { pg8::Gemm gm{(const bf16_t*)(Zl + Z_HIDK), (const bf16_t*)(wsl + WS_W2K + j * SZ_W2), 4096, 256, 512, 512, 512};
                    pg8::StaticOrder S; S.init(4096, 256, opq(G), opq(bx)); EpiCmp2<0> E{(bf16_t*)(Zl + Z_KCMP)}; pg8::gemm_phase(lds, gm, S, E); }
                else if (bx < 32) { pg8::Gemm gm{(const bf16_t*)(Zl + Z_HIDV), (const bf16_t*)(wsl + WS_W2V + j * SZ_W2), 4096, 256, 512, 512, 512};
                    pg8::StaticOrder S; S.init(4096, 256, opq(G), opq(bx) - 16); EpiCmp2<1> E{(bf16_t*)(Zl + Z_VCMPT)}; pg8::gemm_phase(lds, gm, S, E); }
            }
            SEAM();
            if (EN(7) && ON()) {
#pragma unroll 1
                for (int rp = 0; rp < REP_ATTN; ++rp)
                for (int it = opq(bx), r = 0; it < 1024; it += G, ++r) { const int c = it % 256, rr = it / 256; const int cp = (rr & 1) ? 255 - c : c;
                    const int tq = 63 - (rr * 16 + (cp >> 4)), bgi = cp & 15;
#ifndef NO_ATTN
                    nsa_item(lds, bgi >> 2, bgi & 3, tq, (const bf16_t*)(Zl + Z_Q), (const bf16_t*)(Zl + Z_KS), (const bf16_t*)(Zl + Z_VST), (const bf16_t*)(Zl + Z_KW), (const bf16_t*)(Zl + Z_VWT),
                             (const bf16_t*)(Zl + Z_KCMP), (const bf16_t*)(Zl + Z_VCMPT), (const float*)(Zl + Z_GL), YBl);
#endif
                }
                __syncthreads();
            }
            SEAM();
        }
        if (EN(8) && ON()) { pg8::Gemm gm{YBl, (const bf16_t*)(wsl + (even ? WS_WOUT : WS_COUT) + j * SZ_SQ), T_TOK, DM, DM, DM, DM};
            pg8::StaticOrder S; S.init(T_TOK, DM, opq(G), opq(bx)); EpiF32<0> E{hin, a.out, nullptr, DM}; pg8::gemm_phase(lds, gm, S, E); }
        SEAM();
        if (EN(9) && ON()) rmsnorm_rows<false>(a.out, a.in[22] + layer * DM, XNl, nullptr, bx, NGW);
        SEAM();
        if (EN(10) && ON())
#pragma unroll 1
        for (int rpu = 0; rpu < REP_UP; ++rpu) { pg8::Gemm gm{XNl, (const bf16_t*)(wsl + WS_WUP + layer * SZ_UP), T_TOK, DFF, DM, DM, DM};
            pg8::StaticOrder S; S.init(T_TOK, DFF, opq(G), opq(bx)); EpiBf16<1> E{(bf16_t*)Zl, DFF, nullptr}; pg8::gemm_phase(lds, gm, S, E); }
        SEAM();
        if (EN(11) && ON()) { pg8::Gemm gm{(const bf16_t*)Zl, (const bf16_t*)(wsl + WS_WDN + layer * SZ_UP), T_TOK, DM, DFF, DFF, DFF};
            pg8::StaticOrder S; S.init(T_TOK, DM, opq(G), opq(bx)); EpiF32<0> E{a.out, a.out, nullptr, DM}; pg8::gemm_phase(lds, gm, S, E); }
        SEAM();
        if (EN(12) && ON()) {
            { pg8::Gemm gm{(const bf16_t*)(wsl + WS_PB) + (size_t)layer * T_TOK * PLE, (const bf16_t*)(wsl + WS_WP + layer * SZ_WP), T_TOK, DM, PLE, PLE, PLE};
              pg8::StaticOrder S; S.init(T_TOK, DM, opq(G), opq(bx)); EpiF32<2> E{nullptr, (float*)Zl, nullptr, DM}; pg8::gemm_phase(lds, gm, S, E); }
            asm volatile("" ::: "memory");
            rmsnorm_rows<false>(a.out, a.in[25] + layer * DM, XNl, nullptr, bx, NGW);
        }
        SEAM();
        if (EN(13) && ON()) { pg8::Gemm gm{XNl, (const bf16_t*)(wsl + WS_WG + layer * SZ_SQ), T_TOK, DM, DM, DM, DM};
            pg8::StaticOrder S; S.init(T_TOK, DM, opq(G), opq(bx)); EpiF32<1> E{a.out, a.out, (const float*)Zl, DM}; pg8::gemm_phase(lds, gm, S, E); }
        SEAM();
    }
    if (EN(14) && ON()) rmsnorm_rows<true>(a.out, a.in[28], nullptr, a.out, bx, NGW);
#undef ON
#undef SEAM
}
constexpr int N_PHASES = 1 + 2 * 9 + 2 * 11 + 1;

extern "C" void kernel_launch(void* const* d_in, const int* in_sizes, int n_in, void* d_out, int out_size, void* d_ws, size_t ws_size, hipStream_t stream) {
    static int grid = 0;
    if (grid == 0) {
        if (n_in != 29 || ws_size < WS_END) { fprintf(stderr, "kernel_launch: unexpected n_in %d / ws %zu (need %zu)\n", n_in, ws_size, (size_t)WS_END); grid = -1; return; }
        int dev = 0, cus = 0, per_cu = 0;
        hipGetDevice(&dev); hipDeviceGetAttribute(&cus, hipDeviceAttributeMultiprocessorCount, dev);
        if (hipFuncSetAttribute((const void*)fwd_kernel, hipFuncAttributeMaxDynamicSharedMemorySize, LDS_BYTES) != hipSuccess) { fprintf(stderr, "hipFuncSetAttribute failed\n"); grid = -1; return; }
        if (hipOccupancyMaxActiveBlocksPerMultiprocessor(&per_cu, (const void*)fwd_kernel, 512, LDS_BYTES) != hipSuccess || per_cu < 1) { fprintf(stderr, "occupancy query: %d\n", per_cu); per_cu = 1; }
        (void)hipGetLastError();
        grid = cus;
    }
    if (grid < 0) return;
    Args a{};
    for (int i = 0; i < 29; ++i) a.in[i] = (const float*)d_in[i];
    a.out = (float*)d_out; a.ws = (unsigned char*)d_ws;
#if MK_ONE_LAUNCH
    (void)hipMemsetAsync((unsigned char*)d_ws + WS_BAR, 0, XCD_BAR_WORDS * 4, stream);
    a.lo = 0; a.hi = 1 << 30; a.one = 1; a.pad = 0;
    void* args[] = {&a};
    hipError_t e = hipLaunchCooperativeKernel((const void*)fwd_kernel, dim3(grid), dim3(512), args, LDS_BYTES, stream);
    if (e != hipSuccess) fprintf(stderr, "cooperative launch failed: %s (grid %d)\n", hipGetErrorString(e), grid);
#else
    for (int p = 0; p < N_PHASES; ++p) { a.lo = p; a.hi = p + 1; a.one = 0; a.pad = 0;
        hipLaunchKernelGGL(fwd_kernel, dim3(grid), dim3(512), LDS_BYTES, stream, a); }
#endif
}
```

Before: 9.192 ms.

## Fold RMSNorm into GEMM epilogues via per-row sum-of-squares and pre-scaled weights

Removes the standalone RMSNorm passes before each projection. Residual-writing GEMM epilogues now also emit a bf16 copy of the output and per-tile partial sums of squares. Consuming GEMMs rescale their accumulators by the recomputed per-row rstd, and the norm gains are folded into the bf16 weight conversion. The PLE projection GEMM moves into the out-projection phase, the attention tile is restructured to stage Q in LDS with an optional mask path, and LDS is enlarged. This saves full-tensor read/write passes and grid barriers, at the cost of extra workspace, epilogue work and reordered rounding.

```diff
diff --git a/kernel.hip b/kernel.hip
--- a/kernel.hip
+++ b/kernel.hip
@@ -51,7 +51,7 @@
     return 0.5f * x * (1.0f + th);
 }
 
-__device__ __forceinline__ unsigned char* opqp(unsigned char* p) { asm volatile("" : "+s"(p)); return p; }
+__device__ __forceinline__ unsigned char* opqp(unsigned char* p) { size_t z = 0; asm volatile("" : "+s"(z)); return p + z; }
 __device__ __forceinline__ int opq(int v) { asm volatile("" : "+s"(v)); return v; }
 __device__ __forceinline__ int opaque_tid() { int t = threadIdx.x; asm volatile("" : "+v"(t)); return t; }
 namespace pg8 {
@@ -226,9 +226,15 @@
     __syncthreads();
 }
 
+__device__ __forceinline__ float row_rstd(const float* rp, int row, int fq, int lane) {
+    const f32x4 a = *(const f32x4*)(rp + (size_t)row * 32 + fq * 8), b = *(const f32x4*)(rp + (size_t)row * 32 + fq * 8 + 4);
+    float s = ((a[0] + a[1]) + (a[2] + a[3])) + ((b[0] + b[1]) + (b[2] + b[3]));
+    s += shx(s, lane, 16); s += shx(s, lane, 32);
+    return rsqrtf(s * (1.f / DM) + EPSV);
+}
 template <int ACT  > struct EpiBf16 {
     static constexpr bool PERM = true;
-    bf16_t* O; int ldc; const float* bias;
+    bf16_t* O; int ldc; const float* bias; const float* rss;
     __device__ __forceinline__ void operator()(const f32x4 (&acc)[2][2][4][2], const Unit& u, int wr, int wc, int fr, int fq) const {
         const int row0 = u.pm * BM + wr * 64 + fr, col0 = u.pn * BM + wc * 32 + 8 * fq;
         f32x4 bv[2][2];
@@ -236,12 +242,19 @@
         for (int bj = 0; bj < 2; ++bj)
 #pragma unroll
             for (int n = 0; n < 2; ++n) bv[bj][n] = (ACT == 2) ? *(const f32x4*)(bias + col0 + bj * HALF + 4 * n) : (f32x4){0.f, 0.f, 0.f, 0.f};
+        float rsv[2][4];
 #pragma unroll
         for (int ai = 0; ai < 2; ++ai)
 #pragma unroll
+            for (int m = 0; m < 4; ++m) rsv[ai][m] = rss ? row_rstd(rss, row0 + ai * HALF + m * 16, fq, fq * 16 + fr) : 1.f;
+        asm volatile("" ::: "memory");
+#pragma unroll
+        for (int ai = 0; ai < 2; ++ai)
+#pragma unroll
             for (int m = 0; m < 4; ++m) { bf16_t* rowp = O + (size_t)(row0 + ai * HALF + m * 16) * ldc + col0;
-#pragma unroll
-                for (int bj = 0; bj < 2; ++bj) { f32x4 v0 = acc[ai][bj][m][0] + bv[bj][0], v1 = acc[ai][bj][m][1] + bv[bj][1];
+                const float rs = rsv[ai][m];
+#pragma unroll
+                for (int bj = 0; bj < 2; ++bj) { f32x4 v0 = acc[ai][bj][m][0] * rs + bv[bj][0], v1 = acc[ai][bj][m][1] * rs + bv[bj][1];
                     if (ACT == 1) {
 #pragma unroll
                         for (int j = 0; j < 4; ++j) { const float a = fmaxf(v0[j], 0.f), b = fmaxf(v1[j], 0.f); v0[j] = a * a; v1[j] = b * b; } }
@@ -254,36 +267,58 @@
 };
 template <int MODE> struct EpiF32 {
     static constexpr bool PERM = false;
-    const float* base; float* out; const float* pp; int ldc;
+    const float* base; float* out; const float* pp; int ldc; bf16_t* hb; float* rss_out; const float* rss_in;
     __device__ __forceinline__ void operator()(const f32x4 (&acc)[2][2][4][2], const Unit& u, int wr, int wc, int fr, int fq) const {
-        const int row0 = u.pm * BM + wr * 64 + fr, col0 = u.pn * BM + wc * 32 + 4 * fq;
-#pragma unroll
-        for (int ai = 0; ai < 2; ++ai)
-#pragma unroll
-            for (int m = 0; m < 4; ++m) { const size_t off = (size_t)(row0 + ai * HALF + m * 16) * ldc + col0;
-#pragma unroll
-                for (int bj = 0; bj < 2; ++bj)
-#pragma unroll
-                    for (int n = 0; n < 2; ++n) { const size_t o2 = off + bj * HALF + n * 16; f32x4 a = acc[ai][bj][m][n];
-                        if (MODE == 0) { a = a + *(const f32x4*)(base + o2); }
-                        if (MODE == 1) { const f32x4 b = *(const f32x4*)(base + o2), p = *(const f32x4*)(pp + o2);
-#pragma unroll
-                            for (int j = 0; j < 4; ++j) a[j] = b[j] + sigmoidf_(a[j]) * p[j]; }
-                        *(f32x4*)(out + o2) = a; }
+        const int row0 = u.pm * BM + wr * 64 + fr, col0 = u.pn * BM + wc * 32 + 4 * fq; const int lane = fq * 16 + fr;
+        float rinv[8];
+#pragma unroll
+        for (int g = 0; g < 8; ++g) rinv[g] = (MODE == 1) ? row_rstd(rss_in, row0 + (g >> 2) * HALF + (g & 3) * 16, fq, lane) : 1.f;
+        f32x4 bc[4], pc[4];
+        if (MODE != 2) {
+#pragma unroll
+            for (int q = 0; q < 4; ++q) { const size_t o2 = (size_t)row0 * ldc + col0 + (q >> 1) * HALF + (q & 1) * 16; bc[q] = *(const f32x4*)(base + o2); if (MODE == 1) pc[q] = *(const f32x4*)(pp + o2); } }
+#pragma unroll
+        for (int g = 0; g < 8; ++g) { const int ai = g >> 2, m = g & 3; const int row = row0 + ai * HALF + m * 16; const size_t off = (size_t)row * ldc + col0;
+            f32x4 av[4];
+#pragma unroll
+            for (int q = 0; q < 4; ++q) { f32x4 a = acc[ai][q >> 1][m][q & 1];
+                if (MODE == 0) a = a + bc[q];
+                if (MODE == 1) {
+#pragma unroll
+                    for (int j = 0; j < 4; ++j) a[j] = bc[q][j] + sigmoidf_(a[j] * rinv[g]) * pc[q][j]; }
+                av[q] = a; }
+            if (MODE != 2) { asm volatile("" : "+v"(av[0]), "+v"(av[1]), "+v"(av[2]), "+v"(av[3]));
+                if (g < 7) { const int rown = row0 + ((g + 1) >> 2) * HALF + ((g + 1) & 3) * 16;
+#pragma unroll
+                    for (int q = 0; q < 4; ++q) { const size_t o2 = (size_t)rown * ldc + col0 + (q >> 1) * HALF + (q & 1) * 16; bc[q] = *(const f32x4*)(base + o2); if (MODE == 1) pc[q] = *(const f32x4*)(pp + o2); } }
                 asm volatile("" ::: "memory"); }
+            float ss = 0.f;
+#pragma unroll
+            for (int q = 0; q < 4; ++q) { const size_t o2 = off + (q >> 1) * HALF + (q & 1) * 16; const f32x4 a = av[q];
+                *(f32x4*)(out + o2) = a;
+                if (MODE != 2) { ss += (a[0] * a[0] + a[1] * a[1]) + (a[2] * a[2] + a[3] * a[3]); u32x2 w; w.x = pk2(a[0], a[1]); w.y = pk2(a[2], a[3]); *(u32x2*)(hb + o2) = w; } }
+            if (MODE != 2) { ss += shx(ss, lane, 16); ss += shx(ss, lane, 32); if (fq == 0) rss_out[(size_t)row * 32 + u.pn * 4 + wc] = ss; }
+        }
     }
 };
 struct EpiNsa {
     static constexpr bool PERM = true;
-    bf16_t *Q, *KC, *VC, *KS, *VST, *KW, *VWT; float* GL;
+    bf16_t *Q, *KC, *VC, *KS, *VST, *KW, *VWT; float* GL; const float* rss;
     __device__ __forceinline__ void operator()(const f32x4 (&acc)[2][2][4][2], const Unit& u, int wr, int wc, int fr, int fq) const {
         const int row0 = u.pm * BM + wr * 64 + fr; const int pn = u.pn;
+        float rsv[2][4];
 #pragma unroll
         for (int ai = 0; ai < 2; ++ai)
 #pragma unroll
+            for (int m = 0; m < 4; ++m) rsv[ai][m] = row_rstd(rss, row0 + ai * HALF + m * 16, fq, fq * 16 + fr);
+        asm volatile("" ::: "memory");
+#pragma unroll
+        for (int ai = 0; ai < 2; ++ai)
+#pragma unroll
             for (int m = 0; m < 4; ++m) { const int row = row0 + ai * HALF + m * 16; const int b = row >> 12, s = row & 4095;
-#pragma unroll
-                for (int bj = 0; bj < 2; ++bj) { const f32x4 v0 = acc[ai][bj][m][0], v1 = acc[ai][bj][m][1];
+                const float rs = rsv[ai][m];
+#pragma unroll
+                for (int bj = 0; bj < 2; ++bj) { const f32x4 v0 = acc[ai][bj][m][0] * rs, v1 = acc[ai][bj][m][1] * rs;
                     const int cl = bj * HALF + wc * 32 + 8 * fq;
                     if (pn < 8) { u32x4 w; w.x = pk2(v0[0], v0[1]); w.y = pk2(v0[2], v0[3]); w.z = pk2(v1[0], v1[1]); w.w = pk2(v1[2], v1[3]);
                         *(u32x4*)(Q + (size_t)row * 2048 + pn * 256 + cl) = w; }
@@ -346,10 +381,12 @@
 constexpr size_t Z_Q = 0, Z_KC = (size_t)T_TOK * DM * 2, Z_VC = Z_KC + SZ_KV, Z_KS = Z_VC + SZ_KV, Z_VST = Z_KS + SZ_KV, Z_KW = Z_VST + SZ_KV, Z_VWT = Z_KW + SZ_KV;
 constexpr size_t Z_GL = Z_VWT + SZ_KV, Z_HIDK = Z_GL + (size_t)T_TOK * 48 * 4, Z_HIDV = Z_HIDK + (size_t)4096 * 512 * 2, Z_KCMP = Z_HIDV + (size_t)4096 * 512 * 2, Z_VCMPT = Z_KCMP + (size_t)4096 * 128 * 2;
 constexpr size_t WS_BAR = WS_Z + (size_t)T_TOK * DFF * 2;
-constexpr size_t WS_END = WS_BAR + XCD_BAR_WORDS * 4 + 256;
+constexpr size_t WS_ROWSS = WS_BAR + XCD_BAR_WORDS * 4 + 256;
+constexpr size_t WS_PP = WS_ROWSS + (size_t)13 * T_TOK * 32 * 4;
+constexpr size_t WS_END = WS_PP + (size_t)T_TOK * DM * 4;
 static_assert(Z_VCMPT + 4096 * 128 * 2 <= (size_t)T_TOK * DFF * 2, "z region");
 static_assert(WS_END <= (size_t)1 << 30, "workspace");
-constexpr int LDS_BYTES = pg8::STAGE_BYTES + 64;
+constexpr int LDS_BYTES = 147456;
 
 struct Args { const float* in[29]; float* out; unsigned char* ws; int lo, hi, one, pad; };
 
@@ -360,19 +397,20 @@
 #pragma unroll
     for (int i = 0; i < 32; ++i) v[i] = ok ? p[(size_t)(2 * i) * ldw] : 0.f;
 }
-__device__ __forceinline__ void titem_store(const float (&v)[32], int N, bf16_t* WT, int ldt, LAS float* scr, int item, int lane) {
+__device__ __forceinline__ void titem_store(const float (&v)[32], int N, bf16_t* WT, int ldt, LAS float* scr, int item, int lane, const float* gk) {
     const int nblk = (N + 31) / 32, kb = item / nblk, nb = item % nblk, k0 = 64 * kb, n0 = 32 * nb;
 #pragma unroll
     for (int i = 0; i < 32; ++i) scr[(2 * i + (lane >> 5)) * 33 + (lane & 31)] = v[i];
     asm volatile("s_waitcnt lgkmcnt(0)" ::: "memory");
     const int c = lane & 7;
+    f32x4 g0 = (f32x4){1.f, 1.f, 1.f, 1.f}, g1 = g0; if (gk) { g0 = *(const f32x4*)(gk + k0 + 8 * c); g1 = *(const f32x4*)(gk + k0 + 8 * c + 4); }
 #pragma unroll
     for (int j = 0; j < 4; ++j) { const int n = (lane >> 3) + 8 * j; const LAS float* s = scr + (8 * c) * 33 + n;
-        u32x4 o; o.x = pk2(s[0 * 33], s[1 * 33]); o.y = pk2(s[2 * 33], s[3 * 33]); o.z = pk2(s[4 * 33], s[5 * 33]); o.w = pk2(s[6 * 33], s[7 * 33]);
+        u32x4 o; o.x = pk2(s[0 * 33] * g0[0], s[1 * 33] * g0[1]); o.y = pk2(s[2 * 33] * g0[2], s[3 * 33] * g0[3]); o.z = pk2(s[4 * 33] * g1[0], s[5 * 33] * g1[1]); o.w = pk2(s[6 * 33] * g1[2], s[7 * 33] * g1[3]);
         if (n0 + n < N) *(u32x4*)(WT + (size_t)(n0 + n) * ldt + k0 + 8 * c) = o; }
     asm volatile("s_waitcnt lgkmcnt(0)" ::: "memory");
 }
-__device__ __forceinline__ void conv_mat(const float* W, int K, int N, int ldw, bf16_t* WT, int ldt, LAS float* scr, int gw, int NGW, int lane, int& rot) {
+__device__ __forceinline__ void conv_mat(const float* W, int K, int N, int ldw, bf16_t* WT, int ldt, LAS float* scr, int gw, int NGW, int lane, int& rot, const float* gk = nullptr) {
     const int nitems = (K / 64) * ((N + 31) / 32);
     int it = gw - rot; if (it < 0) it += NGW;
     rot = (rot + nitems) % NGW;
@@ -381,18 +419,19 @@
     titem_load(va, W, N, ldw, it, lane);
     for (;;) {
         const int n1 = it + NGW; if (n1 < nitems) titem_load(vb, W, N, ldw, n1, lane);
-        titem_store(va, N, WT, ldt, scr, it, lane);
+        titem_store(va, N, WT, ldt, scr, it, lane, gk);
         if (n1 >= nitems) break;
         const int n2 = n1 + NGW; if (n2 < nitems) titem_load(va, W, N, ldw, n2, lane);
-        titem_store(vb, N, WT, ldt, scr, n1, lane);
+        titem_store(vb, N, WT, ldt, scr, n1, lane, gk);
         if (n2 >= nitems) break;
         it = n2;
     }
 }
-__device__ __forceinline__ void conv_plain(const float* src, int rows, int ncols, int lds_, bf16_t* dst, int ldd, int gt, int NGT) {
+__device__ __forceinline__ void conv_plain(const float* src, int rows, int ncols, int lds_, bf16_t* dst, int ldd, int gt, int NGT, const float* gk = nullptr) {
     const int cpr = ncols / 8; const long total = (long)rows * cpr;
     for (long i = gt; i < total; i += NGT) { const int r = (int)(i / cpr), c = (int)(i % cpr) * 8;
-        const f32x4 a = *(const f32x4*)(src + (size_t)r * lds_ + c), b = *(const f32x4*)(src + (size_t)r * lds_ + c + 4);
+        f32x4 a = *(const f32x4*)(src + (size_t)r * lds_ + c), b = *(const f32x4*)(src + (size_t)r * lds_ + c + 4);
+        if (gk) { const float gg = gk[r]; a = a * gg; b = b * gg; }
         u32x4 o; o.x = f2bf(a[0]) | (f2bf(a[1]) << 16); o.y = f2bf(a[2]) | (f2bf(a[3]) << 16); o.z = f2bf(b[0]) | (f2bf(b[1]) << 16); o.w = f2bf(b[2]) | (f2bf(b[3]) << 16);
         *(u32x4*)(dst + (size_t)r * ldd + c) = o; }
 }
@@ -419,6 +458,17 @@
     }
 }
 
+__device__ __forceinline__ void rows_to_bf16_ss(const float* X, bf16_t* O, float* rss, int bx, int NGW) {
+    const int tid = opaque_tid(), lane = tid & 63; const int gw = opq(bx) * 8 + __builtin_amdgcn_readfirstlane(tid >> 6);
+    for (int r = gw; r < T_TOK; r += NGW) {
+        const float* xr = X + (size_t)r * DM; f32x4 v[8]; float s = 0.f;
+#pragma unroll
+        for (int j = 0; j < 8; ++j) { v[j] = *(const f32x4*)(xr + (lane + 64 * j) * 4); s += (v[j][0] * v[j][0] + v[j][1] * v[j][1]) + (v[j][2] * v[j][2] + v[j][3] * v[j][3]); }
+        s = wave_sum(s, lane); if (lane < 32) rss[(size_t)r * 32 + lane] = (lane == 0) ? s : 0.f;
+#pragma unroll
+        for (int j = 0; j < 8; ++j) { u32x2 w; w.x = pk2(v[j][0], v[j][1]); w.y = pk2(v[j][2], v[j][3]); *(u32x2*)(O + (size_t)r * DM + (lane + 64 * j) * 4) = w; }
+    }
+}
 __device__ __forceinline__ void lru_item(LAS unsigned char* lds, int item, const bf16_t* ZE, const float* conv_w, const float* conv_b,
                                          const bf16_t* WrT, const bf16_t* WiT, const float* b_r, const float* b_i, const float* lam, bf16_t* YB) {
     const int tid = opaque_tid(), w = __builtin_amdgcn_readfirstlane(tid >> 6), lane = tid & 63, fr = lane & 15, fq = lane >> 4;
@@ -524,7 +574,7 @@
 }
 
 constexpr int KT_PITCH = 272, VT_PITCH = 144;
-constexpr int AL_KT = 0, AL_VT = 64 * KT_PITCH, AL_IMPA = 36864, AL_IMPB = AL_IMPA + 64 * 65 * 4, AL_SEL = AL_IMPB + 64 * 65 * 4, AL_UNI = AL_SEL + 512;
+constexpr int AL_KT = 0, AL_VT = 64 * KT_PITCH, AL_IMPA = 36864, AL_IMPB = AL_IMPA + 64 * 65 * 4, AL_SEL = AL_IMPB + 64 * 65 * 4, AL_UNI = AL_SEL + 512, AL_Q = 73728, Q_WAVE = 32 * KT_PITCH;
 constexpr float QSCALE2 = 0.08838834764831845f * LOG2E;
 constexpr float NEGB = -1e30f;
 
@@ -540,58 +590,79 @@
     *(LAS u32x4*)(lds + AL_VT + vr * VT_PITCH + vc * 16) = R.v[0]; *(LAS u32x4*)(lds + AL_VT + vr * VT_PITCH + 64 + vc * 16) = R.v[1];
 }
 template <int MODE>
-__device__ __forceinline__ void attn_tile(LAS unsigned char* lds, const bf16x8 (&qf)[2][4], f32x4 (&O)[2][8], float (&m)[2], float (&l)[2], const int (&tpos)[2], float slope2,
-                                          int kp0, int kstride, const bool (&selbit)[2], int fr, int fq, int wv, int tile64, int lane) {
+__device__ __forceinline__ void attn_tile(bool MASK, LAS unsigned char* lds, f32x4 (&O)[2][8], float (&m)[2], float (&l)[2], const int (&tpos)[2], float slope2,
+                                          int kp0, const bool (&selbit)[2], int fr, int fq, int wv, int tile64, int lane) {
+    constexpr int KS = (MODE <= 1) ? 16 : 1;
     f32x4 s[2][4];
 #pragma unroll
     for (int ci = 0; ci < 2; ++ci)
 #pragma unroll
         for (int k4 = 0; k4 < 4; ++k4) s[ci][k4] = (f32x4){0.f, 0.f, 0.f, 0.f};
 #pragma unroll
-    for (int k4 = 0; k4 < 4; ++k4)
-#pragma unroll
-        for (int kk = 0; kk < 4; ++kk) { const bf16x8 kf = *(const LAS bf16x8*)(lds + AL_KT + (k4 * 16 + fr) * KT_PITCH + kk * 64 + fq * 16);
-            s[0][k4] = __builtin_amdgcn_mfma_f32_16x16x32_bf16(kf, qf[0][kk], s[0][k4], 0, 0, 0);
-            s[1][k4] = __builtin_amdgcn_mfma_f32_16x16x32_bf16(kf, qf[1][kk], s[1][k4], 0, 0, 0); }
+    for (int kk = 0; kk < 4; ++kk) {
+        const bf16x8 q0 = *(const LAS bf16x8*)(lds + AL_Q + wv * Q_WAVE + fr * KT_PITCH + kk * 64 + fq * 16);
+        const bf16x8 q1 = *(const LAS bf16x8*)(lds + AL_Q + wv * Q_WAVE + (16 + fr) * KT_PITCH + kk * 64 + fq * 16);
+#pragma unroll
+        for (int k4 = 0; k4 < 4; ++k4) { const bf16x8 kf = *(const LAS bf16x8*)(lds + AL_KT + (k4 * 16 + fr) * KT_PITCH + kk * 64 + fq * 16);
+            s[0][k4] = __builtin_amdgcn_mfma_f32_16x16x32_bf16(kf, q0, s[0][k4], 0, 0, 0);
+            s[1][k4] = __builtin_amdgcn_mfma_f32_16x16x32_bf16(kf, q1, s[1][k4], 0, 0, 0); } }
+    const float sk = slope2 * (float)KS;
+    float alpha[2] = {1.f, 1.f};
 #pragma unroll
     for (int ci = 0; ci < 2; ++ci) {
+        const int base = tpos[ci] - kp0 - KS * (fq * 4);
+        const float bb = -slope2 * (float)base;
         float mx = NEGB;
 #pragma unroll
         for (int k4 = 0; k4 < 4; ++k4)
 #pragma unroll
-            for (int j = 0; j < 4; ++j) { const int kidx = k4 * 16 + fq * 4 + j; const int dist = tpos[ci] - (kp0 + kstride * kidx);
-                bool ok = dist >= 0; if (MODE == 3) ok = ok && dist < 512; if (MODE == 2) ok = ok && selbit[ci];
-                const float sv = ok ? (s[ci][k4][j] * QSCALE2 - slope2 * (float)dist) : 2.0f * NEGB;
-                s[ci][k4][j] = sv; mx = fmaxf(mx, sv); }
+            for (int j = 0; j < 4; ++j) {
+                s[ci][k4][j] = __builtin_fmaf(s[ci][k4][j], QSCALE2, __builtin_fmaf(sk, (float)(k4 * 16 + j), bb)); }
+        if (MASK) {
+#pragma unroll
+            for (int k4 = 0; k4 < 4; ++k4)
+#pragma unroll
+                for (int j = 0; j < 4; ++j) { const int c = KS * (k4 * 16 + j); bool ok = c <= base; if (MODE == 3) ok = ok && (base - c < 512); s[ci][k4][j] = ok ? s[ci][k4][j] : 2.0f * NEGB; } }
+#pragma unroll
+        for (int k4 = 0; k4 < 4; ++k4)
+#pragma unroll
+            for (int j = 0; j < 4; ++j) mx = fmaxf(mx, s[ci][k4][j]);
+        if (MODE == 2) mx = selbit[ci] ? mx : NEGB;
         if (MODE != 1) {
             mx = fmaxf(mx, shx(mx, lane, 16)); mx = fmaxf(mx, shx(mx, lane, 32));
-            const float mn = fmaxf(m[ci], mx); const float alpha = exp2f(m[ci] - mn); m[ci] = mn;
+            const float mn = fmaxf(m[ci], mx); alpha[ci] = __builtin_amdgcn_exp2f(m[ci] - mn); m[ci] = mn;
             float ps = 0.f;
 #pragma unroll
             for (int k4 = 0; k4 < 4; ++k4)
 #pragma unroll
-                for (int j = 0; j < 4; ++j) { const float p = exp2f(s[ci][k4][j] - mn); s[ci][k4][j] = p; ps += p; }
-            l[ci] = l[ci] * alpha + ps;
-            if (MODE != 0) {
-#pragma unroll
-                for (int dt = 0; dt < 8; ++dt) O[ci][dt] = O[ci][dt] * alpha; }
+                for (int j = 0; j < 4; ++j) { const float p = __builtin_amdgcn_exp2f(s[ci][k4][j] - mn); s[ci][k4][j] = p; ps += p; }
+            if (MODE == 2) ps = selbit[ci] ? ps : 0.f;
+            l[ci] = l[ci] * alpha[ci] + ps;
         } else {
 #pragma unroll
             for (int k4 = 0; k4 < 4; ++k4) {
 #pragma unroll
-                for (int j = 0; j < 4; ++j) s[ci][k4][j] = exp2f(s[ci][k4][j] - m[ci]) * l[ci];
+                for (int j = 0; j < 4; ++j) s[ci][k4][j] = __builtin_amdgcn_exp2f(s[ci][k4][j] - m[ci]) * l[ci];
                 float a = (s[ci][k4][0] + s[ci][k4][1]) + (s[ci][k4][2] + s[ci][k4][3]); float b3 = s[ci][k4][3];
                 a += shx(a, lane, 1); a += shx(a, lane, 2); b3 += shx(b3, lane, 1); b3 += shx(b3, lane, 2);
                 if ((fr & 3) == 0) { const int tl = wv * 8 + ci * 4 + (fr >> 2); const int ms = tile64 * 16 + k4 * 4 + fq;
                     ((LAS float*)(lds + AL_IMPA))[tl * 65 + ms] = a; ((LAS float*)(lds + AL_IMPB))[tl * 65 + ms + 1] = b3; } }
         }
     }
+    if (MODE >= 2) {
+        if (__builtin_amdgcn_ballot_w64(alpha[0] != 1.f || alpha[1] != 1.f) != 0ull) {
+#pragma unroll
+            for (int ci = 0; ci < 2; ++ci)
+#pragma unroll
+                for (int dt = 0; dt < 8; ++dt) O[ci][dt] = O[ci][dt] * alpha[ci]; }
+    }
     if (MODE != 0) {
 #pragma unroll
         for (int ks = 0; ks < 2; ++ks) {
             bf16x8 pf[2];
 #pragma unroll
             for (int ci = 0; ci < 2; ++ci) { u32x4 w; w.x = pk2(s[ci][2 * ks][0], s[ci][2 * ks][1]); w.y = pk2(s[ci][2 * ks][2], s[ci][2 * ks][3]); w.z = pk2(s[ci][2 * ks + 1][0], s[ci][2 * ks + 1][1]); w.w = pk2(s[ci][2 * ks + 1][2], s[ci][2 * ks + 1][3]);
+                if (MODE == 2) { w.x = selbit[ci] ? w.x : 0u; w.y = selbit[ci] ? w.y : 0u; w.z = selbit[ci] ? w.z : 0u; w.w = selbit[ci] ? w.w : 0u; }
                 pf[ci] = __builtin_bit_cast(bf16x8, w); }
 #pragma unroll
             for (int dt = 0; dt < 8; ++dt) { const LAS unsigned char* vp = lds + AL_VT + (dt * 16 + fr) * VT_PITCH + (ks * 32 + fq * 4) * 2;
@@ -612,12 +683,12 @@
     LAS unsigned long long* UNI = (LAS unsigned long long*)(lds + AL_UNI);
     __syncthreads();
     for (int i = tid; i < 2 * 64 * 65; i += 512) IMPA[i] = 0.f;
-    int tpos[2]; bf16x8 qf[2][4];
+    int tpos[2];
 #pragma unroll
     for (int ci = 0; ci < 2; ++ci) { tpos[ci] = t0 + wv * 8 + ci * 4 + (fr >> 2);
         const bf16_t* qp = Q + ((size_t)(b * SEQ + tpos[ci])) * DM + head * 128 + fq * 8;
 #pragma unroll
-        for (int kk = 0; kk < 4; ++kk) qf[ci][kk] = *(const bf16x8*)(qp + kk * 32);
+        for (int kk = 0; kk < 4; ++kk) *(LAS bf16x8*)(lds + AL_Q + wv * Q_WAVE + (ci * 16 + fr) * KT_PITCH + kk * 64 + fq * 16) = *(const bf16x8*)(qp + kk * 32);
     }
     const float slope2 = exp2f(-0.5f * (float)(head + 1)) * LOG2E;
     f32x4 O[2][8]; float m[2], l[2]; bool selbit[2] = {true, true};
@@ -633,7 +704,7 @@
     for (int ct = 0; ct < nct; ++ct) {
         __syncthreads(); stage_store(R, lds, tid); __syncthreads();
         if (ct + 1 < nct) stage_load(R, kcb + (size_t)(ct + 1) * 64 * 128, vcb + (ct + 1) * 64, 256, tid);
-        attn_tile<0>(lds, qf, O, m, l, tpos, slope2, 16 * (ct * 64) + 31, 16, selbit, fr, fq, wv, ct, lane);
+        attn_tile<0>(1024 * ct + 1039 > t0, lds, O, m, l, tpos, slope2, 16 * (ct * 64) + 31, selbit, fr, fq, wv, ct, lane);
     }
 #pragma unroll
     for (int ci = 0; ci < 2; ++ci) { float lt = l[ci]; lt += shx(lt, lane, 16); lt += shx(lt, lane, 32); l[ci] = lt > 0.f ? 1.0f / lt : 0.f; }
@@ -641,7 +712,7 @@
     for (int ct = 0; ct < nct; ++ct) {
         __syncthreads(); stage_store(R, lds, tid); __syncthreads();
         if (ct + 1 < nct) stage_load(R, kcb + (size_t)(ct + 1) * 64 * 128, vcb + (ct + 1) * 64, 256, tid);
-        attn_tile<1>(lds, qf, O, m, l, tpos, slope2, 16 * (ct * 64) + 31, 16, selbit, fr, fq, wv, ct, lane);
+        attn_tile<1>(1024 * ct + 1039 > t0, lds, O, m, l, tpos, slope2, 16 * (ct * 64) + 31, selbit, fr, fq, wv, ct, lane);
     }
 #pragma unroll
     for (int ci = 0; ci < 2; ++ci) { const float gc = GL[((size_t)(b * SEQ + tpos[ci])) * 48 + head];
@@ -676,13 +747,13 @@
     const bf16_t* ksb = KS + (size_t)bg * SEQ * 128; const bf16_t* vsb = VST + (size_t)bg * 128 * SEQ;
     m[0] = m[1] = NEGB; l[0] = l[1] = 0.f;
     {
-        unsigned long long rem = bun; int j = __builtin_ctzll(rem); rem &= rem - 1;
+        unsigned long long rem = bun; int j = 63 - __builtin_clzll(rem); rem &= ~(1ull << j);
         stage_load(R, ksb + (size_t)j * 64 * 128, vsb + j * 64, SEQ, tid);
         for (;;) {
             __syncthreads(); stage_store(R, lds, tid); __syncthreads();
-            const int jn = rem ? __builtin_ctzll(rem) : -1; if (jn >= 0) { rem &= rem - 1; stage_load(R, ksb + (size_t)jn * 64 * 128, vsb + jn * 64, SEQ, tid); }
+            const int jn = rem ? 63 - __builtin_clzll(rem) : -1; if (jn >= 0) { rem &= ~(1ull << jn); stage_load(R, ksb + (size_t)jn * 64 * 128, vsb + jn * 64, SEQ, tid); }
             if ((wun >> j) & 1ull) { selbit[0] = (selm[0] >> j) & 1ull; selbit[1] = (selm[1] >> j) & 1ull;
-                attn_tile<2>(lds, qf, O, m, l, tpos, slope2, j * 64, 1, selbit, fr, fq, wv, 0, lane); }
+                attn_tile<2>(j == tq, lds, O, m, l, tpos, slope2, j * 64, selbit, fr, fq, wv, 0, lane); }
             if (jn < 0) break; j = jn;
         }
     }
@@ -695,11 +766,11 @@
     m[0] = m[1] = NEGB; l[0] = l[1] = 0.f; selbit[0] = selbit[1] = true;
     {
         const int j0 = tq >= 8 ? tq - 8 : 0;
-        stage_load(R, kwb + (size_t)j0 * 64 * 128, vwb + j0 * 64, SEQ, tid);
-        for (int j = j0; j <= tq; ++j) {
+        stage_load(R, kwb + (size_t)tq * 64 * 128, vwb + tq * 64, SEQ, tid);
+        for (int j = tq; j >= j0; --j) {
             __syncthreads(); stage_store(R, lds, tid); __syncthreads();
-            if (j < tq) stage_load(R, kwb + (size_t)(j + 1) * 64 * 128, vwb + (j + 1) * 64, SEQ, tid);
-            attn_tile<3>(lds, qf, O, m, l, tpos, slope2, j * 64, 1, selbit, fr, fq, wv, 0, lane);
+            if (j > j0) stage_load(R, kwb + (size_t)(j - 1) * 64 * 128, vwb + (j - 1) * 64, SEQ, tid);
+            attn_tile<3>(j == tq || j == tq - 8, lds, O, m, l, tpos, slope2, j * 64, selbit, fr, fq, wv, 0, lane);
         }
     }
 #pragma unroll
@@ -717,15 +788,15 @@
 #define GW() (opq(bx) * 8 + __builtin_amdgcn_readfirstlane(opaque_tid() >> 6))
     unsigned char* ws = a.ws;
     int ph = 0;
-    { volatile LAS unsigned* MISC = (volatile LAS unsigned*)(lds + pg8::STAGE_BYTES); if (threadIdx.x < 16) MISC[threadIdx.x] = 0u; }
+    { volatile LAS unsigned* MISC = (volatile LAS unsigned*)(lds + LDS_BYTES - 64); if (threadIdx.x < 16) MISC[threadIdx.x] = 0u; }
     __syncthreads();
-    (void)xcd_barrier_post((unsigned*)(ws + WS_BAR), (volatile LAS unsigned*)(lds + pg8::STAGE_BYTES));
+    (void)xcd_barrier_post((unsigned*)(ws + WS_BAR), (volatile LAS unsigned*)(lds + LDS_BYTES - 64));
 #ifndef ONLY
 #define ONLY -1
 #endif
 #define EN(id) (ONLY < 0 || ONLY == (id))
 #define ON() (ph >= a.lo && ph < a.hi)
-#define SEAM() do { ++ph; if (a.one) { if (ph == 1) cg::this_grid().sync(); else { XcdBarrier bar; bar.bar = (unsigned*)(opqp(ws) + WS_BAR); bar.x = xb_xcc_id(); bar.st = (volatile LAS unsigned*)(lds + pg8::STAGE_BYTES); xcd_barrier(bar); } } } while (0)
+#define SEAM() do { ++ph; if (a.one) { if (ph == 1) cg::this_grid().sync(); else { XcdBarrier bar; bar.bar = (unsigned*)(opqp(ws) + WS_BAR); bar.x = xb_xcc_id(); bar.st = (volatile LAS unsigned*)(lds + LDS_BYTES - 64); xcd_barrier(bar); } } } while (0)
 
     bf16_t* XN = (bf16_t*)(ws + WS_XN); bf16_t* YB = (bf16_t*)(ws + WS_YB); unsigned char* Z = ws + WS_Z;
     float* posb = (float*)(ws + WS_POSB);
@@ -737,15 +808,15 @@
         LAS float* scr = (LAS float*)(lds + wave * 8448);
         int rot = 0;
         for (int i = 0; i < 4; ++i) {
-            conv_mat(a.in[23] + (size_t)i * DM * DFF, DM, DFF, DFF, (bf16_t*)(ws + WS_WUP + i * SZ_UP), DM, scr, gw, NGW, lane, rot);
+            conv_mat(a.in[23] + (size_t)i * DM * DFF, DM, DFF, DFF, (bf16_t*)(ws + WS_WUP + i * SZ_UP), DM, scr, gw, NGW, lane, rot, a.in[22] + i * DM);
             conv_mat(a.in[24] + (size_t)i * DFF * DM, DFF, DM, DM, (bf16_t*)(ws + WS_WDN + i * SZ_UP), DFF, scr, gw, NGW, lane, rot);
-            conv_mat(a.in[26] + (size_t)i * DM * DM, DM, DM, DM, (bf16_t*)(ws + WS_WG + i * SZ_SQ), DM, scr, gw, NGW, lane, rot);
+            conv_mat(a.in[26] + (size_t)i * DM * DM, DM, DM, DM, (bf16_t*)(ws + WS_WG + i * SZ_SQ), DM, scr, gw, NGW, lane, rot, a.in[25] + i * DM);
             conv_mat(a.in[27] + (size_t)i * PLE * DM, PLE, DM, DM, (bf16_t*)(ws + WS_WP + i * SZ_WP), PLE, scr, gw, NGW, lane, rot);
         }
         for (int j = 0; j < 2; ++j) {
-            conv_mat(a.in[3] + (size_t)j * DM * AB_IN, DM, 2048, AB_IN, (bf16_t*)(ws + WS_WIN + j * SZ_WIN), DM, scr, gw, NGW, lane, rot);
+            conv_mat(a.in[3] + (size_t)j * DM * AB_IN, DM, 2048, AB_IN, (bf16_t*)(ws + WS_WIN + j * SZ_WIN), DM, scr, gw, NGW, lane, rot, a.in[2] + (2 * j) * DM);
             conv_mat(a.in[13] + (size_t)j * DM * DM, DM, DM, DM, (bf16_t*)(ws + WS_WOUT + j * SZ_SQ), DM, scr, gw, NGW, lane, rot);
-            conv_mat(a.in[14] + (size_t)j * DM * C_IN, DM, C_IN, C_IN, (bf16_t*)(ws + WS_CIN + j * SZ_CIN), DM, scr, gw, NGW, lane, rot);
+            conv_mat(a.in[14] + (size_t)j * DM * C_IN, DM, C_IN, C_IN, (bf16_t*)(ws + WS_CIN + j * SZ_CIN), DM, scr, gw, NGW, lane, rot, a.in[2] + (2 * j + 1) * DM);
             conv_mat(a.in[21] + (size_t)j * DM * DM, DM, DM, DM, (bf16_t*)(ws + WS_COUT + j * SZ_SQ), DM, scr, gw, NGW, lane, rot);
             conv_mat(a.in[16] + (size_t)j * 4096 * 512, 4096, 512, 512, (bf16_t*)(ws + WS_W1K + j * SZ_W1), 4096, scr, gw, NGW, lane, rot);
             conv_mat(a.in[19] + (size_t)j * 4096 * 512, 4096, 512, 512, (bf16_t*)(ws + WS_W1V + j * SZ_W1), 4096, scr, gw, NGW, lane, rot);
@@ -757,12 +828,13 @@
             }
             for (int gI = 0; gI < 4; ++gI)
                 conv_mat(a.in[11] + ((size_t)j * 4 + gI) * 65536, 256, 256, 256, (bf16_t*)(ws + WS_POOLT + j * SZ_POOLT) + gI * 65536, 256, scr, gw, NGW, lane, rot);
-            conv_plain(a.in[3] + (size_t)j * DM * AB_IN + 2048, DM, 1024, AB_IN, (bf16_t*)(ws + WS_WU + j * SZ_WU), 1024, gt, NGT);
+            conv_plain(a.in[3] + (size_t)j * DM * AB_IN + 2048, DM, 1024, AB_IN, (bf16_t*)(ws + WS_WU + j * SZ_WU), 1024, gt, NGT, a.in[2] + (2 * j) * DM);
             zero_fill16(ws + WS_CIN + j * SZ_CIN + (size_t)C_IN * DM * 2, (size_t)(C_INP - C_IN) * DM * 2, gt, NGT);
             zero_fill16(ws + WS_W2K + j * SZ_W2 + (size_t)128 * 512 * 2, (size_t)128 * 512 * 2, gt, NGT);
             zero_fill16(ws + WS_W2V + j * SZ_W2 + (size_t)128 * 512 * 2, (size_t)128 * 512 * 2, gt, NGT);
         }
         conv_plain(a.in[1], 4 * T_TOK, PLE, PLE, (bf16_t*)(ws + WS_PB), PLE, gt, NGT);
+        rows_to_bf16_ss(a.in[0], XN, (float*)(ws + WS_ROWSS), bx, NGW);
         __syncthreads();
         for (int it = gw; it < 4 * 8; it += NGW) { const int q = it >> 3, fc = it & 7, j = q >> 1;
             const float* pos = a.in[(q & 1) ? 18 : 15] + (size_t)j * 4096; const float* w1 = a.in[(q & 1) ? 19 : 16] + (size_t)j * 4096 * 512 + fc * 64 + lane;
@@ -775,22 +847,23 @@
         if (bx < 64) { const int j = bx >> 5, gI = (bx >> 3) & 3, pn = bx & 7;
             pg8::Gemm gm{(const bf16_t*)(ws + WS_POOLT + j * SZ_POOLT) + gI * 65536, (const bf16_t*)(ws + WS_WU + j * SZ_WU) + gI * 256, 256, 2048, 256, 256, 1024};
             pg8::StaticOrder S; S.init(256, 2048, G, pn);
-            EpiBf16<0> E{(bf16_t*)(ws + WS_WIN + j * SZ_WIN) + (size_t)(2048 + gI * 256) * DM, DM, nullptr};
+            EpiBf16<0> E{(bf16_t*)(ws + WS_WIN + j * SZ_WIN) + (size_t)(2048 + gI * 256) * DM, DM, nullptr, nullptr};
             pg8::gemm_phase(lds, gm, S, E); }
     }
+    SEAM();
 #pragma unroll 1
     for (int layer = 0; layer < 4; ++layer) {
         const int j = layer >> 1; const bool even = (layer & 1) == 0;
         unsigned char* wsl = opqp(ws); unsigned char* Zl = wsl + WS_Z; bf16_t* XNl = (bf16_t*)(wsl + WS_XN); bf16_t* YBl = (bf16_t*)(wsl + WS_YB); float* posbl = (float*)(wsl + WS_POSB);
         const float* hin = (layer == 0) ? a.in[0] : a.out;
-        if (EN(2) && ON()) rmsnorm_rows<false>(hin, a.in[2] + layer * DM, XNl, nullptr, bx, NGW);
-        SEAM();
+        float* RSS = (float*)(wsl + WS_ROWSS); float* PPl = (float*)(wsl + WS_PP);
+        const bf16_t* Ain = (layer == 0) ? XNl : YBl;
         if (EN(3) && ON()) {
-            if (even) { pg8::Gemm gm{XNl, (const bf16_t*)(wsl + WS_WIN + j * SZ_WIN), T_TOK, AB_IN, DM, DM, DM};
-                pg8::StaticOrder S; S.init(T_TOK, AB_IN, opq(G), opq(bx)); EpiBf16<0> E{(bf16_t*)Zl, AB_IN, nullptr}; pg8::gemm_phase(lds, gm, S, E); }
-            else { pg8::Gemm gm{XNl, (const bf16_t*)(wsl + WS_CIN + j * SZ_CIN), T_TOK, C_INP, DM, DM, DM};
+            if (even) { pg8::Gemm gm{Ain, (const bf16_t*)(wsl + WS_WIN + j * SZ_WIN), T_TOK, AB_IN, DM, DM, DM};
+                pg8::StaticOrder S; S.init(T_TOK, AB_IN, opq(G), opq(bx)); EpiBf16<0> E{(bf16_t*)Zl, AB_IN, nullptr, RSS + (size_t)(layer * 3) * T_TOK * 32}; pg8::gemm_phase(lds, gm, S, E); }
+            else { pg8::Gemm gm{Ain, (const bf16_t*)(wsl + WS_CIN + j * SZ_CIN), T_TOK, C_INP, DM, DM, DM};
                 pg8::StaticOrder S; S.init(T_TOK, C_INP, opq(G), opq(bx));
-                EpiNsa E{(bf16_t*)(Zl + Z_Q), (bf16_t*)(Zl + Z_KC), (bf16_t*)(Zl + Z_VC), (bf16_t*)(Zl + Z_KS), (bf16_t*)(Zl + Z_VST), (bf16_t*)(Zl + Z_KW), (bf16_t*)(Zl + Z_VWT), (float*)(Zl + Z_GL)};
+                EpiNsa E{(bf16_t*)(Zl + Z_Q), (bf16_t*)(Zl + Z_KC), (bf16_t*)(Zl + Z_VC), (bf16_t*)(Zl + Z_KS), (bf16_t*)(Zl + Z_VST), (bf16_t*)(Zl + Z_KW), (bf16_t*)(Zl + Z_VWT), (float*)(Zl + Z_GL), RSS + (size_t)(layer * 3) * T_TOK * 32};
                 pg8::gemm_phase(lds, gm, S, E); }
         }
         SEAM();
@@ -811,7 +884,7 @@
                 if (bx < 64) { const int kv = bx >> 5;
                     pg8::Gemm gm{(const bf16_t*)(Zl + (kv ? Z_VC : Z_KC)), (const bf16_t*)(wsl + (kv ? WS_W1V : WS_W1K) + j * SZ_W1), 4096, 512, 4096, 2048, 4096};
                     pg8::StaticOrder S; S.init(4096, 512, opq(G), opq(bx) & 31);
-                    EpiBf16<2> E{(bf16_t*)(Zl + (kv ? Z_HIDV : Z_HIDK)), 512, posbl + (j * 2 + kv) * 512}; pg8::gemm_phase(lds, gm, S, E); }
+                    EpiBf16<2> E{(bf16_t*)(Zl + (kv ? Z_HIDV : Z_HIDK)), 512, posbl + (j * 2 + kv) * 512, nullptr}; pg8::gemm_phase(lds, gm, S, E); }
             }
             SEAM();
             if (EN(6) && ON()) {
@@ -836,27 +909,20 @@
             SEAM();
         }
         if (EN(8) && ON()) { pg8::Gemm gm{YBl, (const bf16_t*)(wsl + (even ? WS_WOUT : WS_COUT) + j * SZ_SQ), T_TOK, DM, DM, DM, DM};
-            pg8::StaticOrder S; S.init(T_TOK, DM, opq(G), opq(bx)); EpiF32<0> E{hin, a.out, nullptr, DM}; pg8::gemm_phase(lds, gm, S, E); }
-        SEAM();
-        if (EN(9) && ON()) rmsnorm_rows<false>(a.out, a.in[22] + layer * DM, XNl, nullptr, bx, NGW);
+            pg8::StaticOrder S; S.init(T_TOK, DM, opq(G), opq(bx)); EpiF32<0> E{hin, a.out, nullptr, DM, XNl, RSS + (size_t)(layer * 3 + 1) * T_TOK * 32, nullptr}; pg8::gemm_phase(lds, gm, S, E);
+            { pg8::Gemm gp{(const bf16_t*)(wsl + WS_PB) + (size_t)layer * T_TOK * PLE, (const bf16_t*)(wsl + WS_WP + layer * SZ_WP), T_TOK, DM, PLE, PLE, PLE};
+              pg8::StaticOrder S2; S2.init(T_TOK, DM, opq(G), opq(bx)); EpiF32<2> E2{nullptr, PPl, nullptr, DM, nullptr, nullptr, nullptr}; pg8::gemm_phase(lds, gp, S2, E2); } }
         SEAM();
         if (EN(10) && ON())
 #pragma unroll 1
         for (int rpu = 0; rpu < REP_UP; ++rpu) { pg8::Gemm gm{XNl, (const bf16_t*)(wsl + WS_WUP + layer * SZ_UP), T_TOK, DFF, DM, DM, DM};
-            pg8::StaticOrder S; S.init(T_TOK, DFF, opq(G), opq(bx)); EpiBf16<1> E{(bf16_t*)Zl, DFF, nullptr}; pg8::gemm_phase(lds, gm, S, E); }
+            pg8::StaticOrder S; S.init(T_TOK, DFF, opq(G), opq(bx)); EpiBf16<1> E{(bf16_t*)Zl, DFF, nullptr, RSS + (size_t)(layer * 3 + 1) * T_TOK * 32}; pg8::gemm_phase(lds, gm, S, E); }
         SEAM();
         if (EN(11) && ON()) { pg8::Gemm gm{(const bf16_t*)Zl, (const bf16_t*)(wsl + WS_WDN + layer * SZ_UP), T_TOK, DM, DFF, DFF, DFF};
-            pg8::StaticOrder S; S.init(T_TOK, DM, opq(G), opq(bx)); EpiF32<0> E{a.out, a.out, nullptr, DM}; pg8::gemm_phase(lds, gm, S, E); }
-        SEAM();
-        if (EN(12) && ON()) {
-            { pg8::Gemm gm{(const bf16_t*)(wsl + WS_PB) + (size_t)layer * T_TOK * PLE, (const bf16_t*)(wsl + WS_WP + layer * SZ_WP), T_TOK, DM, PLE, PLE, PLE};
-              pg8::StaticOrder S; S.init(T_TOK, DM, opq(G), opq(bx)); EpiF32<2> E{nullptr, (float*)Zl, nullptr, DM}; pg8::gemm_phase(lds, gm, S, E); }
-            asm volatile("" ::: "memory");
-            rmsnorm_rows<false>(a.out, a.in[25] + layer * DM, XNl, nullptr, bx, NGW);
-        }
+            pg8::StaticOrder S; S.init(T_TOK, DM, opq(G), opq(bx)); EpiF32<0> E{a.out, a.out, nullptr, DM, XNl, RSS + (size_t)(layer * 3 + 2) * T_TOK * 32, nullptr}; pg8::gemm_phase(lds, gm, S, E); }
         SEAM();
         if (EN(13) && ON()) { pg8::Gemm gm{XNl, (const bf16_t*)(wsl + WS_WG + layer * SZ_SQ), T_TOK, DM, DM, DM, DM};
-            pg8::StaticOrder S; S.init(T_TOK, DM, opq(G), opq(bx)); EpiF32<1> E{a.out, a.out, (const float*)Zl, DM}; pg8::gemm_phase(lds, gm, S, E); }
+            pg8::StaticOrder S; S.init(T_TOK, DM, opq(G), opq(bx)); EpiF32<1> E{a.out, a.out, PPl, DM, YBl, RSS + (size_t)(layer * 3 + 3) * T_TOK * 32, RSS + (size_t)(layer * 3 + 2) * T_TOK * 32}; pg8::gemm_phase(lds, gm, S, E); }
         SEAM();
     }
     if (EN(14) && ON()) rmsnorm_rows<true>(a.out, a.in[28], nullptr, a.out, bx, NGW);
```

Measured after the change: 9.008 ms. 1.02x faster.
